# Performance work log

Measured on AMD Instinct MI355X. Metric: run time of the kernel, lower is better.

Reference implementation:

```python
"""Interleaved hybrid decoder trunk: 2 layers, each = macaron half-step SwiGLU FFN -> token mixer -> half-step SwiGLU FFN,
all with DeepNorm post-LayerNorm residuals. Layer i uses mixer (i mod 2): 0 = short gated convolution (LFM2 / Hymba style),
1 = gated linear attention (GLA, chunked, data-dependent low-rank forget gate). 16 learned meta tokens are prepended
before the first layer and dropped at the end.

Inputs:  x (BATCH, SEQ, D_MODEL) float32 plus parameters (see setup_inputs).
Output:  (BATCH, SEQ, D_MODEL).
"""
import jax, jax.numpy as jnp
from jax import lax

D_MODEL = 1024
BATCH = 4
SEQ = 8192
DEPTH = 2

N_META = 16
N_MIXERS = 2
D_FF = 2816
CONV_WIDTH = 3
GLA_HEADS = 4
GLA_DK = D_MODEL // 2
GLA_DV = D_MODEL
GLA_HEAD_K = GLA_DK // GLA_HEADS
GLA_HEAD_V = GLA_DV // GLA_HEADS
GLA_GATE_RANK = 16
GLA_GATE_NORMALIZER = 16.0
GLA_CHUNK = 64
DEEPNORM_ALPHA = (2.0 * DEPTH) ** 0.25
DEEPNORM_BETA = (8.0 * DEPTH) ** -0.25
LN_EPS = 1e-5
RMS_EPS = 1e-6
N_CONV_LAYERS = (DEPTH + 1) // 2
N_GLA_LAYERS = DEPTH // 2


def layer_norm(x, gain, bias):
    xf = x.astype(jnp.float32)
    mu = jnp.mean(xf, axis=-1, keepdims=True)
    var = jnp.mean(jnp.square(xf - mu), axis=-1, keepdims=True)
    y = (xf - mu) * lax.rsqrt(var + LN_EPS) * gain.astype(jnp.float32) + bias.astype(jnp.float32)
    return y.astype(x.dtype)


def swiglu_ffn(h, w_in, w_out):
    gate, up = jnp.split(h @ w_in, 2, axis=-1)
    return (jax.nn.silu(gate) * up) @ w_out


def short_conv_mixer(h, w_in, w_conv, w_out):
    bgate, cgate, u = jnp.split(h @ w_in, 3, axis=-1)
    u = cgate * u
    L = u.shape[1]
    up = jnp.pad(u, ((0, 0), (CONV_WIDTH - 1, 0), (0, 0)))
    conv = w_conv[0] * up[:, 0:L]
    for tap in range(1, CONV_WIDTH):
        conv = conv + w_conv[tap] * up[:, tap:tap + L]
    return (bgate * conv) @ w_out


def gla_mixer(h, w_in, w_gate_up, b_gate, norm_w, w_out):
    bsz, L, _ = h.shape
    f32 = jnp.float32
    splits = [GLA_DK, 2 * GLA_DK, 2 * GLA_DK + GLA_DV, 2 * GLA_DK + 2 * GLA_DV]
    q, k, v, g, gz = jnp.split(h @ w_in, splits, axis=-1)
    log_a = jax.nn.log_sigmoid((gz @ w_gate_up + b_gate).astype(f32)) / GLA_GATE_NORMALIZER
    q = q.astype(f32) * (GLA_HEAD_K ** -0.5)
    k = k.astype(f32)
    v = v.astype(f32)
    pad = (-L) % GLA_CHUNK
    padw = ((0, 0), (pad, 0), (0, 0))
    q, k, v, log_a = (jnp.pad(t, padw) for t in (q, k, v, log_a))
    Lp = L + pad
    nc = Lp // GLA_CHUNK

    def to_chunks(t, d):
        return t.reshape(bsz, nc, GLA_CHUNK, GLA_HEADS, d).transpose(1, 0, 3, 2, 4)

    q = to_chunks(q, GLA_HEAD_K)
    k = to_chunks(k, GLA_HEAD_K)
    v = to_chunks(v, GLA_HEAD_V)
    b = jnp.cumsum(to_chunks(log_a, GLA_HEAD_K), axis=3)
    b_ref = b[:, :, :, GLA_CHUNK // 2:GLA_CHUNK // 2 + 1, :]
    b_last = b[:, :, :, -1:, :]
    scores = jnp.einsum('nbhik,nbhjk->nbhij', q * jnp.exp(b - b_ref), k * jnp.exp(b_ref - b))
    causal = jnp.tril(jnp.ones((GLA_CHUNK, GLA_CHUNK), dtype=bool))
    scores = jnp.where(causal, scores, 0.0)
    o_intra = jnp.einsum('nbhij,nbhjv->nbhiv', scores, v)
    q_inter = q * jnp.exp(b)
    k_state = k * jnp.exp(b_last - b)
    decay = jnp.exp(b_last[:, :, :, 0, :])

    def step(state, xs):
        qi, ks, vi, dec = xs
        o = jnp.einsum('bhck,bhkv->bhcv', qi, state)
        state = dec[..., None] * state + jnp.einsum('bhck,bhcv->bhkv', ks, vi)
        return state, o

    s0 = jnp.zeros((bsz, GLA_HEADS, GLA_HEAD_K, GLA_HEAD_V), f32)
    _, o_inter = lax.scan(step, s0, (q_inter, k_state, v, decay))
    o = (o_intra + o_inter).transpose(1, 0, 3, 2, 4).reshape(bsz, Lp, GLA_HEADS, GLA_HEAD_V)[:, pad:]
    o = o * lax.rsqrt(jnp.mean(jnp.square(o), axis=-1, keepdims=True) + RMS_EPS) * norm_w.astype(f32)
    o = o.reshape(bsz, L, GLA_DV).astype(h.dtype) * jax.nn.silu(g)
    return o @ w_out


def setup_inputs(seed: int = 0) -> dict:
    key = jax.random.key(seed)
    ks = jax.random.split(key, 16)
    nrm = jax.random.normal
    D, F = D_MODEL, D_FF
    gla_in_width = 2 * GLA_DK + 2 * GLA_DV + GLA_GATE_RANK
    return {
        "x": nrm(ks[0], (BATCH, SEQ, D), jnp.float32),
        "meta_tokens": nrm(ks[1], (N_META, D), jnp.float32),
        "ln_gain": 1.0 + 0.02 * nrm(ks[2], (DEPTH, 3, D), jnp.float32),
        "ln_bias": 0.02 * nrm(ks[3], (DEPTH, 3, D), jnp.float32),
        "ffn_w_in": nrm(ks[4], (DEPTH, 2, D, 2 * F), jnp.float32) * D ** -0.5,
        "ffn_w_out": nrm(ks[5], (DEPTH, 2, F, D), jnp.float32) * (F ** -0.5 * DEEPNORM_BETA),
        "conv_w_in": nrm(ks[6], (N_CONV_LAYERS, D, 3 * D), jnp.float32) * D ** -0.5,
        "conv_w": nrm(ks[7], (N_CONV_LAYERS, CONV_WIDTH, D), jnp.float32) * CONV_WIDTH ** -0.5,
        "conv_w_out": nrm(ks[8], (N_CONV_LAYERS, D, D), jnp.float32) * (D ** -0.5 * DEEPNORM_BETA),
        "gla_w_in": nrm(ks[9], (N_GLA_LAYERS, D, gla_in_width), jnp.float32) * D ** -0.5,
        "gla_w_gate_up": nrm(ks[10], (N_GLA_LAYERS, GLA_GATE_RANK, GLA_DK), jnp.float32) * GLA_GATE_RANK ** -0.5,
        "gla_b_gate": 0.01 * nrm(ks[11], (N_GLA_LAYERS, GLA_DK), jnp.float32),
        "gla_norm_w": 1.0 + 0.02 * nrm(ks[12], (N_GLA_LAYERS, GLA_HEAD_V), jnp.float32),
        "gla_w_out": nrm(ks[13], (N_GLA_LAYERS, GLA_DV, D), jnp.float32) * (GLA_DV ** -0.5 * DEEPNORM_BETA),
    }


def reference(x, meta_tokens, ln_gain, ln_bias, ffn_w_in, ffn_w_out, conv_w_in, conv_w, conv_w_out,
              gla_w_in, gla_w_gate_up, gla_b_gate, gla_norm_w, gla_w_out):
    bsz = x.shape[0]
    meta = jnp.broadcast_to(meta_tokens[None].astype(x.dtype), (bsz, N_META, D_MODEL))
    h = jnp.concatenate([meta, x], axis=1)
    for i in range(DEPTH):
        h = layer_norm(DEEPNORM_ALPHA * h + 0.5 * swiglu_ffn(h, ffn_w_in[i, 0], ffn_w_out[i, 0]),
                       ln_gain[i, 0], ln_bias[i, 0])
        j = i // N_MIXERS
        if i % N_MIXERS == 0:
            mix = short_conv_mixer(h, conv_w_in[j], conv_w[j], conv_w_out[j])
        else:
            mix = gla_mixer(h, gla_w_in[j], gla_w_gate_up[j], gla_b_gate[j], gla_norm_w[j], gla_w_out[j])
        h = layer_norm(DEEPNORM_ALPHA * h + mix, ln_gain[i, 1], ln_bias[i, 1])
        h = layer_norm(DEEPNORM_ALPHA * h + 0.5 * swiglu_ffn(h, ffn_w_in[i, 1], ffn_w_out[i, 1]),
                       ln_gain[i, 2], ln_bias[i, 2])
    return h[:, N_META:]
```

## Files before the change

### kernel.hip

```cpp
#include <hip/hip_runtime.h>
#include <hip/hip_cooperative_groups.h>
#include <cstdio>
#include <cstdint>
namespace cg = cooperative_groups;

namespace pg8 {
#define PG8_LAS __attribute__((address_space(3)))
typedef unsigned short bf16_t;
typedef short bf16x8 __attribute__((ext_vector_type(8)));
typedef float f32x4 __attribute__((ext_vector_type(4)));
typedef unsigned u32x4 __attribute__((ext_vector_type(4)));
typedef unsigned u32x2 __attribute__((ext_vector_type(2)));
constexpr int BM = 256, BK = 64, HALF = 128, HTB = HALF * BK * 2  , STAGE_BYTES = 8 * HTB, NXCD = 8, WGM = 8;

__host__ __device__ __forceinline__ int lds_byte(int r, int c) { const int st = (r >> 4) * 2 + (c >> 5), rr = r & 15, cc = c & 31, ob = rr * 64 + cc * 2; return st * 1024 + (ob ^ (((ob >> 9) & 1) << 5)); }
__host__ __device__ __forceinline__ void stage_rc(int b, int& R, int& C) { const int st = b / 1024, sb = b % 1024, swz = sb ^ (((sb >> 9) & 1) << 5); R = (st >> 1) * 16 + swz / 64; C = (st & 1) * 32 + (swz % 64) / 2; }
__host__ __device__ __forceinline__ int perm32(int rho) { const int n = rho >> 4, i = rho & 15; return 8 * (i >> 2) + 4 * n + (i & 3); }

struct Unit { int pm, pn; };
struct Gemm { const bf16_t* A; const bf16_t* Bt; int M, N, K; };

struct StaticOrder {
    int nM, nN, nwg, G, c, rev = 0, pm0 = 0;
    __host__ __device__ void init(int M, int N, int G_, int c_) { nM = M / BM; nN = N / BM; nwg = nM * nN; G = G_; c = c_; }
    __host__ __device__ bool next(int i, Unit& u) const {
        const long L = (long)i * G + c; if (L >= nwg) return false;
        int wgid = rev ? nwg - 1 - (int)L : (int)L;
        { const int q = nwg / NXCD, r = nwg % NXCD, xcd = wgid % NXCD, off = wgid / NXCD; wgid = (xcd < r ? xcd * (q + 1) : r * (q + 1) + (xcd - r) * q) + off; }
        const int nig = WGM * nN, gid = wgid / nig, fm = gid * WGM, gsz = (nM - fm) < WGM ? (nM - fm) : WGM;
        u.pm = fm + ((wgid % nig) % gsz); u.pn = (wgid % nig) / gsz; if (pm0) u.pm &= 7; return true;
    }
    __device__ __forceinline__ void a_ready(const Unit&) const {}
    __device__ __forceinline__ void done(const Unit&) const {}
};

__device__ __forceinline__ unsigned cvt_pk_bf16(float lo, float hi) { unsigned r; asm volatile("v_cvt_pk_bf16_f32 %0, %1, %2" : "=v"(r) : "v"(lo), "v"(hi)); return r; }
__device__ __forceinline__ float silu_f(float x) { return x * __builtin_amdgcn_rcpf(1.0f + __builtin_amdgcn_exp2f(-1.44269504089f * x)); }
__device__ __forceinline__ u32x4 pack8(const f32x4 a, const f32x4 b) { u32x4 w; w.x = cvt_pk_bf16(a[0], a[1]); w.y = cvt_pk_bf16(a[2], a[3]); w.z = cvt_pk_bf16(b[0], b[1]); w.w = cvt_pk_bf16(b[2], b[3]); return w; }

constexpr int MROWS_REAL = 32768;

struct EpiSwiGLU {
    static constexpr bool PERM = true, AFTER_DRAIN = false;
    bf16_t* O; int ldc;
    __device__ __forceinline__ void operator()(const f32x4 (&acc)[2][2][4][2], const Unit& u, int wr, int wc, int fr, int fq) const {
        const int row0 = u.pm * BM + wr * 64 + fr, col0 = u.pn * HALF + wc * 32 + 8 * fq;
#pragma unroll
        for (int ai = 0; ai < 2; ++ai)
#pragma unroll
            for (int m = 0; m < 4; ++m) {
                bf16_t* rowp = O + (size_t)(row0 + ai * HALF + m * 16) * ldc + col0;
                f32x4 a0, a1;
#pragma unroll
                for (int j = 0; j < 4; ++j) { a0[j] = silu_f(acc[ai][0][m][0][j]) * acc[ai][1][m][0][j]; a1[j] = silu_f(acc[ai][0][m][1][j]) * acc[ai][1][m][1][j]; }
                *(u32x4*)rowp = pack8(a0, a1);
            }
    }
};

struct EpiResid {
    static constexpr bool PERM = false, AFTER_DRAIN = false;
    const float* Rreal; const float* Rmeta; float* Oreal; float* Ometa; const float* stats; const float* gain; const float* bias; float alpha, scale; int light = 0;
    __device__ __forceinline__ void operator()(const f32x4 (&acc)[2][2][4][2], const Unit& u, int wr, int wc, int fr, int fq) const {
        const float* src = Rreal + (size_t)u.pm * BM * 1024;
        float* dst = Oreal + (size_t)u.pm * BM * 1024;
        const int r0 = wr * 64 + fr, col0 = u.pn * BM + wc * 32 + 4 * fq;
        float mean[2][4], rstd[2][4];
#pragma unroll
        for (int ai = 0; ai < 2; ++ai)
#pragma unroll
            for (int m = 0; m < 4; ++m) {
                mean[ai][m] = 0.f; rstd[ai][m] = 1.f;
                if (stats) { const float2 s = *(const float2*)(stats + (size_t)(u.pm * BM + r0 + ai * HALF + m * 16) * 2); mean[ai][m] = s.x; rstd[ai][m] = s.y; }
            }
#pragma unroll
        for (int bj = 0; bj < 2; ++bj)
#pragma unroll
            for (int n = 0; n < 2; ++n) {
                const int c = col0 + bj * HALF + n * 16;
                f32x4 gv = (f32x4){1.f, 1.f, 1.f, 1.f}, bv = (f32x4){0.f, 0.f, 0.f, 0.f};
                if (stats) { gv = *(const f32x4*)(gain + c); bv = *(const f32x4*)(bias + c); }
#pragma unroll
                for (int ai = 0; ai < 2; ++ai)
#pragma unroll
                    for (int m = 0; m < 4; ++m) {
                        const size_t off = (size_t)(r0 + ai * HALF + m * 16) * 1024 + c;
                        const f32x4 x = light ? (f32x4){0.f, 0.f, 0.f, 0.f} : *(const f32x4*)(src + off);
                        const f32x4 h = (x - mean[ai][m]) * rstd[ai][m] * gv + bv;
                        *(f32x4*)(dst + off) = h * alpha + acc[ai][bj][m][n] * scale;
                    }
                asm volatile("" ::: "memory");
            }
    }
};

struct EpiConvIn {
    static constexpr bool PERM = true, AFTER_DRAIN = false;
    bf16_t* CU; bf16_t* BG;
    __device__ __forceinline__ void operator()(const f32x4 (&acc)[2][2][4][2], const Unit& u, int wr, int wc, int fr, int fq) const {
        const int row0 = u.pm * BM + wr * 64 + fr;
        if (u.pn < 8) {
            const int col0 = u.pn * HALF + wc * 32 + 8 * fq;
#pragma unroll
            for (int ai = 0; ai < 2; ++ai)
#pragma unroll
                for (int m = 0; m < 4; ++m) {
                    bf16_t* rowp = CU + (size_t)(row0 + ai * HALF + m * 16) * 1024 + col0;
                    *(u32x4*)rowp = pack8(acc[ai][0][m][0] * acc[ai][1][m][0], acc[ai][0][m][1] * acc[ai][1][m][1]);
                }
        } else {
            const int col0 = (u.pn - 8) * BM + wc * 32 + 8 * fq;
#pragma unroll
            for (int ai = 0; ai < 2; ++ai)
#pragma unroll
                for (int m = 0; m < 4; ++m) {
                    bf16_t* rowp = BG + (size_t)(row0 + ai * HALF + m * 16) * 1024 + col0;
#pragma unroll
                    for (int bj = 0; bj < 2; ++bj) *(u32x4*)(rowp + bj * HALF) = pack8(acc[ai][bj][m][0], acc[ai][bj][m][1]);
                }
        }
    }
};

struct EpiGlaIn {
    static constexpr bool PERM = true, AFTER_DRAIN = false;
    bf16_t* Q; bf16_t* Kk; bf16_t* V; bf16_t* G; float* GZ; float qscale;
    __device__ __forceinline__ void operator()(const f32x4 (&acc)[2][2][4][2], const Unit& u, int wr, int wc, int fr, int fq) const {
        const int row0 = u.pm * BM + wr * 64 + fr;
        bf16_t* base; int ld, colt; float sc = 1.f; bool act = false;
        if (u.pn < 2) { base = Q; ld = 512; colt = u.pn * BM; sc = qscale; }
        else if (u.pn < 4) { base = Kk; ld = 512; colt = (u.pn - 2) * BM; }
        else if (u.pn < 8) { base = V; ld = 1024; colt = (u.pn - 4) * BM; }
        else { base = G; ld = 1024; colt = (u.pn - 8) * BM; act = true; }
        const int col0 = colt + wc * 32 + 8 * fq;
#pragma unroll
        for (int ai = 0; ai < 2; ++ai)
#pragma unroll
            for (int m = 0; m < 4; ++m) {
                bf16_t* rowp = base + (size_t)(row0 + ai * HALF + m * 16) * ld + col0;
#pragma unroll
                for (int bj = 0; bj < 2; ++bj) {
                    f32x4 v0 = acc[ai][bj][m][0] * sc, v1 = acc[ai][bj][m][1] * sc;
                    if (act) {
#pragma unroll
                        for (int j = 0; j < 4; ++j) { v0[j] = silu_f(v0[j]); v1[j] = silu_f(v1[j]); }
                    }
                    *(u32x4*)(rowp + bj * HALF) = pack8(v0, v1);
                }
            }
    }
};

template <class Epi, class Sched, bool ALIGN_EPI = false, bool SP2 = false>
__device__ __forceinline__ void gemm_phase(PG8_LAS unsigned char* lds, const Gemm g, const Sched& S, const Epi& E) {
    int tid_ = threadIdx.x; asm volatile("" : "+v"(tid_));
    const int tid = tid_, wid = __builtin_amdgcn_readfirstlane(tid >> 6), lane = tid & 63, wr = wid >> 2, wc = wid & 3, fr = lane & 15, fq = lane >> 4;
    const int K = g.K, nt = K / BK;
    unsigned voffA[2], voffB[2];
#pragma unroll
    for (int i = 0; i < 2; ++i) { int R, C; stage_rc(tid * 16 + i * 8192, R, C); const int Rb = Epi::PERM ? ((R & ~31) + perm32(R & 31)) : R;
        voffA[i] = (unsigned)(R * K + C) * 2u; voffB[i] = (unsigned)(Rb * K + C) * 2u; }
    const size_t kstep = (size_t)(BK * 2);
    const size_t hstep = (size_t)HALF * K * 2;
    const size_t tstep = 2 * hstep;
    const unsigned ldsw = (unsigned)wid * 1024u;
    const int aoff = lds_byte(wr * 64 + fr, fq * 8), boff = lds_byte(wc * 32 + fr, fq * 8);
#define PG8_SA(b, h) (((b) * 2 + (h)) * HTB)
#define PG8_SB(b, h) ((4 + (b) * 2 + (h)) * HTB)
#define PG8_STAGE(bufoff, gbase, voff) do { _Pragma("unroll") for (int _i = 0; _i < 2; ++_i) \
        __builtin_amdgcn_global_load_lds((const unsigned*)((const char*)(gbase) + (voff)[_i]), (PG8_LAS unsigned*)(lds + (bufoff) + ldsw + _i * 8192), 16, 0, 0); } while (0)
#define PG8_LDA(dst, b, h) do { _Pragma("unroll") for (int m = 0; m < 4; ++m) _Pragma("unroll") for (int k = 0; k < 2; ++k) dst[m][k] = *(const PG8_LAS bf16x8*)(lds + PG8_SA(b, h) + aoff + m * 2048 + k * 1024); } while (0)
#define PG8_LDB(dst, b, h) do { _Pragma("unroll") for (int n = 0; n < 2; ++n) _Pragma("unroll") for (int k = 0; k < 2; ++k) dst[n][k] = *(const PG8_LAS bf16x8*)(lds + PG8_SB(b, h) + boff + n * 2048 + k * 1024); } while (0)
#define PG8_MMA(ai, bj, At, Bt) do { __builtin_amdgcn_s_setprio(1); _Pragma("unroll") for (int m = 0; m < 4; ++m) _Pragma("unroll") for (int n = 0; n < 2; ++n) _Pragma("unroll") for (int k = 0; k < 2; ++k) \
        acc[ai][bj][m][n] = __builtin_amdgcn_mfma_f32_16x16x32_bf16(Bt[n][k], At[m][k], acc[ai][bj][m][n], 0, 0, 0); __builtin_amdgcn_s_setprio(0); } while (0)
#define PG8_WAIT_V(n) asm volatile("s_waitcnt vmcnt(" #n ")" ::: "memory")
#define PG8_WAIT_L(n) asm volatile("s_waitcnt lgkmcnt(" #n ")" ::: "memory")
#define PG8_BAR __builtin_amdgcn_s_barrier()
#define PG8_SCHED __builtin_amdgcn_sched_barrier(0)
    Unit cur, nxt; int ui = 0;
    if (!S.next(0, cur)) return;
    f32x4 acc[2][2][4][2];
#pragma unroll
    for (int a = 0; a < 2; ++a)
#pragma unroll
        for (int b = 0; b < 2; ++b)
#pragma unroll
            for (int m = 0; m < 4; ++m)
#pragma unroll
                for (int n = 0; n < 2; ++n) acc[a][b][m][n] = (f32x4){0.f, 0.f, 0.f, 0.f};
    bf16x8 At[4][2], B0[2][2], B1[2][2];
    const char* cA = (const char*)g.A + (size_t)cur.pm * tstep; const char* cB = (const char*)g.Bt + (size_t)cur.pn * tstep;
    S.a_ready(cur);
    if constexpr (SP2) {
        PG8_STAGE(PG8_SB(0, 0), cB, voffB); PG8_STAGE(PG8_SB(0, 1), cB + hstep, voffB); PG8_STAGE(PG8_SA(0, 0), cA, voffA); PG8_STAGE(PG8_SA(0, 1), cA + hstep, voffA);
        if (wr == 1) PG8_BAR;
        PG8_WAIT_V(2); PG8_BAR;
        PG8_STAGE(PG8_SB(1, 0), cB + kstep, voffB); PG8_STAGE(PG8_SA(1, 0), cA + kstep, voffA); PG8_STAGE(PG8_SB(1, 1), cB + hstep + kstep, voffB);
        PG8_WAIT_V(6); PG8_BAR;
    } else {
        PG8_STAGE(PG8_SB(0, 0), cB, voffB); PG8_STAGE(PG8_SA(0, 0), cA, voffA); PG8_STAGE(PG8_SB(0, 1), cB + hstep, voffB); PG8_STAGE(PG8_SA(0, 1), cA + hstep, voffA);
        if (wr == 1) PG8_BAR;
        PG8_WAIT_V(4); PG8_BAR;
        PG8_STAGE(PG8_SB(1, 0), cB + kstep, voffB); PG8_STAGE(PG8_SA(1, 0), cA + kstep, voffA); PG8_STAGE(PG8_SB(1, 1), cB + hstep + kstep, voffB);
        PG8_WAIT_V(6); PG8_BAR;
    }
    for (;;) {
        const bool has_next = S.next(ui + 1, nxt);
        const char* nA = has_next ? (const char*)g.A + (size_t)nxt.pm * tstep : cA; const char* nB = has_next ? (const char*)g.Bt + (size_t)nxt.pn * tstep : cB;
        for (int t = 0; t < nt; t += 2) {
            const bool last = (t == nt - 2);
            const char* a1 = cA + (size_t)(t + 1) * kstep;
            const char* a2 = last ? nA : cA + (size_t)(t + 2) * kstep; const char* b2 = last ? nB : cB + (size_t)(t + 2) * kstep;
            const char* a3 = a2 + kstep; const char* b3 = b2 + kstep;
            if (last && has_next) S.a_ready(nxt);
            if constexpr (SP2) {
            PG8_LDB(B0, 0, 0); PG8_LDB(B1, 0, 1); PG8_SCHED; PG8_LDA(At, 0, 0); PG8_STAGE(PG8_SA(1, 1), a1 + hstep, voffA);
            PG8_WAIT_V(8); PG8_WAIT_L(0); PG8_BAR; PG8_MMA(0, 0, At, B0); PG8_MMA(0, 1, At, B1); PG8_BAR; PG8_SCHED;
            PG8_LDA(At, 0, 1); PG8_STAGE(PG8_SB(0, 0), b2, voffB); PG8_STAGE(PG8_SB(0, 1), b2 + hstep, voffB); PG8_STAGE(PG8_SA(0, 0), a2, voffA);
            PG8_WAIT_V(8); PG8_WAIT_L(0); PG8_BAR; PG8_MMA(1, 0, At, B0); PG8_MMA(1, 1, At, B1); PG8_BAR; PG8_SCHED;
            PG8_LDB(B0, 1, 0); PG8_LDB(B1, 1, 1); PG8_SCHED; PG8_LDA(At, 1, 0); PG8_STAGE(PG8_SA(0, 1), a2 + hstep, voffA);
            PG8_WAIT_V(8); PG8_WAIT_L(0); PG8_BAR; PG8_MMA(0, 0, At, B0); PG8_MMA(0, 1, At, B1); PG8_BAR; PG8_SCHED;
            PG8_LDA(At, 1, 1); PG8_STAGE(PG8_SB(1, 0), b3, voffB); PG8_STAGE(PG8_SB(1, 1), b3 + hstep, voffB); PG8_STAGE(PG8_SA(1, 0), a3, voffA);
            PG8_WAIT_V(8); PG8_WAIT_L(0); PG8_BAR; PG8_MMA(1, 0, At, B0); PG8_MMA(1, 1, At, B1); PG8_BAR; PG8_SCHED;
            } else {
            PG8_LDB(B0, 0, 0); PG8_SCHED; PG8_LDA(At, 0, 0); PG8_STAGE(PG8_SA(1, 1), a1 + hstep, voffA);
            PG8_WAIT_L(8); PG8_BAR; PG8_WAIT_L(0); PG8_MMA(0, 0, At, B0); PG8_BAR; PG8_SCHED;
            PG8_LDB(B1, 0, 1); PG8_STAGE(PG8_SB(0, 0), b2, voffB);
            PG8_BAR; PG8_WAIT_L(0); PG8_MMA(0, 1, At, B1); PG8_BAR;
            PG8_LDA(At, 0, 1); PG8_STAGE(PG8_SA(0, 0), a2, voffA);
            PG8_BAR; PG8_WAIT_L(0); PG8_MMA(1, 0, At, B0); PG8_BAR; PG8_SCHED;
            PG8_STAGE(PG8_SB(0, 1), b2 + hstep, voffB);
            PG8_WAIT_V(6); PG8_BAR; PG8_MMA(1, 1, At, B1); PG8_BAR;
            PG8_LDB(B0, 1, 0); PG8_SCHED; PG8_LDA(At, 1, 0); PG8_STAGE(PG8_SA(0, 1), a2 + hstep, voffA);
            PG8_WAIT_L(8); PG8_BAR; PG8_WAIT_L(0); PG8_MMA(0, 0, At, B0); PG8_BAR; PG8_SCHED;
            PG8_LDB(B1, 1, 1); PG8_STAGE(PG8_SB(1, 0), b3, voffB);
            PG8_BAR; PG8_WAIT_L(0); PG8_MMA(0, 1, At, B1); PG8_BAR;
            PG8_LDA(At, 1, 1); PG8_STAGE(PG8_SA(1, 0), a3, voffA);
            PG8_BAR; PG8_WAIT_L(0); PG8_MMA(1, 0, At, B0); PG8_BAR; PG8_SCHED;
            PG8_STAGE(PG8_SB(1, 1), b3 + hstep, voffB);
            PG8_WAIT_V(6); PG8_BAR; PG8_MMA(1, 1, At, B1); PG8_BAR;
            }
        }
        if constexpr (ALIGN_EPI) { if (wr == 0) PG8_BAR; }
        if constexpr (!Epi::AFTER_DRAIN) { E(acc, cur, wr, wc, fr, fq); S.done(cur); }
        if (!has_next) break;
#pragma unroll
        for (int a = 0; a < 2; ++a)
#pragma unroll
            for (int b = 0; b < 2; ++b)
#pragma unroll
                for (int m = 0; m < 4; ++m)
#pragma unroll
                    for (int n = 0; n < 2; ++n) acc[a][b][m][n] = (f32x4){0.f, 0.f, 0.f, 0.f};
        cur = nxt; cA = nA; cB = nB; ++ui;
        if constexpr (ALIGN_EPI) { if (wr == 1) PG8_BAR; }
    }
    PG8_WAIT_V(0);
    if constexpr (!ALIGN_EPI) { if (wr == 0) PG8_BAR; }
    PG8_BAR;
    if constexpr (Epi::AFTER_DRAIN) { E.fused(acc, cur, wr, wc, fr, fq, lds, wid, lane); S.done(cur); }
#undef PG8_SA
#undef PG8_SB
#undef PG8_STAGE
#undef PG8_LDA
#undef PG8_LDB
#undef PG8_MMA
#undef PG8_WAIT_V
#undef PG8_WAIT_L
#undef PG8_BAR
#undef PG8_SCHED
}
}

#define LAS __attribute__((address_space(3)))
typedef unsigned short bf16;
typedef float f32x4 __attribute__((ext_vector_type(4)));
typedef short bf16x8 __attribute__((ext_vector_type(8)));
typedef short s16x4 __attribute__((ext_vector_type(4)));
typedef unsigned u32x4 __attribute__((ext_vector_type(4)));
typedef unsigned u32x2 __attribute__((ext_vector_type(2)));

constexpr int D = 1024, FF = 2816, SEQ = 8192, NB = 4, NMETA = 16;
constexpr int MREAL = NB * SEQ;
constexpr int MMETA0 = MREAL;
constexpr int MPAD = MREAL + 256;
constexpr int NCH = 129;
constexpr int GLA_NIN = 3328;
constexpr float LN_EPS = 1e-5f, RMS_EPS = 1e-6f;
constexpr float ALPHA = 1.41421356237f;

constexpr size_t al256(size_t x) { return (x + 255) & ~(size_t)255; }
constexpr size_t SZ_WFI = (size_t)2 * FF * D * 2, SZ_WFO = (size_t)D * FF * 2;
constexpr size_t WS_WFI = 0;
constexpr size_t WS_WFO = WS_WFI + 4 * SZ_WFI;
constexpr size_t WS_WCI = WS_WFO + 4 * SZ_WFO;
constexpr size_t WS_WCO = WS_WCI + (size_t)3072 * D * 2;
constexpr size_t WS_WGI = WS_WCO + (size_t)D * D * 2;
constexpr size_t WS_WGO = WS_WGI + (size_t)GLA_NIN * D * 2;
constexpr size_t WS_HB = WS_WGO + (size_t)D * D * 2;
constexpr size_t WS_XM = WS_HB + (size_t)MPAD * D * 2;
constexpr size_t WS_METAR = WS_XM + (size_t)256 * D * 4;
constexpr size_t WS_STATS = WS_METAR + (size_t)256 * D * 4;
constexpr size_t WS_BIG = al256(WS_STATS + (size_t)MPAD * 8);
constexpr size_t SZ_ROWBF = (size_t)MPAD * D * 2;
constexpr size_t BIG_ACT = 0;
constexpr size_t BIG_BG = 0, BIG_CU = SZ_ROWBF;
constexpr size_t BIG_Q = 0, BIG_K = SZ_ROWBF / 2, BIG_V = SZ_ROWBF, BIG_G = 2 * SZ_ROWBF, BIG_GZ = 3 * SZ_ROWBF;
constexpr size_t BIG_U = al256(BIG_GZ + (size_t)MPAD * 16 * 4);
constexpr size_t BIG_DEC = BIG_U + (size_t)NCH * 16 * 32768 * 2;
constexpr size_t BIG_END = BIG_DEC + (size_t)NCH * 16 * 128 * 4;
constexpr size_t WS_BAR = al256(WS_BIG + BIG_END);
constexpr size_t WS_BAR_BYTES = 16384;
constexpr size_t WS_END = WS_BAR + WS_BAR_BYTES;
static_assert((size_t)MPAD * FF * 2 <= BIG_END, "act fits");

constexpr int LDS_BYTES = 147456;

struct Params {
    const float* x; const float* meta; const float* ln_gain; const float* ln_bias; const float* ffn_w_in; const float* ffn_w_out;
    const float* conv_w_in; const float* conv_w; const float* conv_w_out; const float* gla_w_in; const float* gla_w_up; const float* gla_b_gate;
    const float* gla_norm_w; const float* gla_w_out; float* out; unsigned char* ws;
};

__device__ __forceinline__ unsigned f2bf(float f) { unsigned u = __builtin_bit_cast(unsigned, f); return (u + 0x7fffu + ((u >> 16) & 1u)) >> 16; }
__device__ __forceinline__ unsigned pk2(float lo, float hi) { return pg8::cvt_pk_bf16(lo, hi); }
__device__ __forceinline__ float bf_lo(unsigned w) { return __builtin_bit_cast(float, w << 16); }
__device__ __forceinline__ float bf_hi(unsigned w) { return __builtin_bit_cast(float, w & 0xffff0000u); }
__device__ __forceinline__ float wave_sum(float v) {
#pragma unroll
    for (int o = 1; o < 64; o <<= 1) v += __shfl_xor(v, o);
    return v;
}
#define LDS_WAIT() asm volatile("s_waitcnt lgkmcnt(0)" ::: "memory")

__device__ __forceinline__ void p0_transpose_item(const float* W, int K, int ldw, int scol, int nvalid, bf16* WT, int n0d, int k0, LAS float* scr, int lane) {
    float tv[32];
#pragma unroll
    for (int i = 0; i < 32; ++i) { const int kk = 2 * i + (lane >> 5), j = lane & 31; tv[i] = (j < nvalid) ? W[(size_t)(k0 + kk) * ldw + scol + j] : 0.f; }
#pragma unroll
    for (int i = 0; i < 32; ++i) { const int kk = 2 * i + (lane >> 5), j = lane & 31; scr[kk * 33 + j] = tv[i]; }
    LDS_WAIT(); asm volatile("" ::: "memory");
    const int c = lane & 7;
#pragma unroll
    for (int jj = 0; jj < 4; ++jj) { const int n = (lane >> 3) + 8 * jj; const LAS float* s = scr + (8 * c) * 33 + n;
        u32x4 o; o.x = pk2(s[0 * 33], s[1 * 33]); o.y = pk2(s[2 * 33], s[3 * 33]); o.z = pk2(s[4 * 33], s[5 * 33]); o.w = pk2(s[6 * 33], s[7 * 33]);
        *(u32x4*)(WT + (size_t)(n0d + n) * K + k0 + 8 * c) = o; }
    LDS_WAIT(); asm volatile("" ::: "memory");
}
__device__ __forceinline__ void p0_matrix(const float* W, int K, int Nsrc, int Ndst, int mode, bf16* WT, LAS float* scr, int lane, int item) {
    const int nblk = Ndst / 32, kb = item / nblk, nb = item % nblk, n0d = nb * 32, k0 = kb * 64;
    int scol = n0d, nvalid = 32;
    if (mode == 1) { const int pn = n0d >> 8, j = n0d & 255; scol = (j < 128) ? 128 * pn + j : FF + 128 * pn + (j - 128); }
    else if (mode == 2) { const int pn = n0d >> 8, j = n0d & 255; scol = (pn < 8) ? ((j < 128) ? 1024 + 128 * pn + j : 2048 + 128 * pn + (j - 128)) : 256 * (pn - 8) + j; }
    else if (mode == 3) { nvalid = Nsrc - n0d; nvalid = nvalid < 0 ? 0 : (nvalid > 32 ? 32 : nvalid); if (nvalid == 0) scol = 0; }
    p0_transpose_item(W, K, Nsrc, scol, nvalid, WT, n0d, k0, scr, lane);
}
__device__ __forceinline__ void p0_prologue(const Params& p, LAS unsigned char* lds, int gw, int NGW, int wave, int lane) {
    LAS float* scr = (LAS float*)(lds + wave * 16384);
    unsigned char* ws = p.ws;
    constexpr int I_FI = (D / 64) * (2 * FF / 32), I_FO = (FF / 64) * (D / 32), I_CI = (D / 64) * (3072 / 32), I_SQ = (D / 64) * (D / 32), I_GI = (D / 64) * (GLA_NIN / 32);
    constexpr int NITEMS = 4 * I_FI + 4 * I_FO + I_CI + I_SQ + I_GI + I_SQ;
    for (int it = gw; it < NITEMS; it += NGW) {
        int r = it;
        if (r < 4 * I_FI) { const int l = r / I_FI; p0_matrix(p.ffn_w_in + (size_t)l * D * 2 * FF, D, 2 * FF, 2 * FF, 1, (bf16*)(ws + WS_WFI + l * SZ_WFI), scr, lane, r % I_FI); continue; } r -= 4 * I_FI;
        if (r < 4 * I_FO) { const int l = r / I_FO; p0_matrix(p.ffn_w_out + (size_t)l * FF * D, FF, D, D, 0, (bf16*)(ws + WS_WFO + l * SZ_WFO), scr, lane, r % I_FO); continue; } r -= 4 * I_FO;
        if (r < I_CI) { p0_matrix(p.conv_w_in, D, 3072, 3072, 2, (bf16*)(ws + WS_WCI), scr, lane, r); continue; } r -= I_CI;
        if (r < I_SQ) { p0_matrix(p.conv_w_out, D, D, D, 0, (bf16*)(ws + WS_WCO), scr, lane, r); continue; } r -= I_SQ;
        if (r < I_GI) { p0_matrix(p.gla_w_in, D, 3088, GLA_NIN, 3, (bf16*)(ws + WS_WGI), scr, lane, r); continue; } r -= I_GI;
        p0_matrix(p.gla_w_out, D, D, D, 0, (bf16*)(ws + WS_WGO), scr, lane, r);
    }
    bf16* HB = (bf16*)(ws + WS_HB); float* METAR = (float*)(ws + WS_METAR);
    for (int m0 = gw; m0 < MREAL + NMETA; m0 += 4 * NGW) {
        f32x4 v[4][4];
#pragma unroll
        for (int r = 0; r < 4; ++r) { const int m = m0 + r * NGW;
            if (m < MREAL + NMETA) { const float* src = (m < MREAL) ? p.x + (size_t)m * D : p.meta + (size_t)(m - MREAL) * D;
#pragma unroll
                for (int j = 0; j < 4; ++j) v[r][j] = ((const f32x4*)src)[lane + 64 * j]; } }
#pragma unroll
        for (int r = 0; r < 4; ++r) { const int m = m0 + r * NGW;
            if (m < MREAL + NMETA) {
                unsigned long long* o8 = (unsigned long long*)(HB + (size_t)m * D) + lane;
#pragma unroll
                for (int j = 0; j < 4; ++j) {
                    o8[64 * j] = (unsigned long long)pk2(v[r][j][0], v[r][j][1]) | ((unsigned long long)pk2(v[r][j][2], v[r][j][3]) << 32);
                    if (m >= MREAL) ((f32x4*)(METAR + (size_t)(m - MREAL) * D))[lane + 64 * j] = v[r][j];
                } } }
    }
}

template <bool FINAL>
__device__ __forceinline__ void ln_phase(const float* Zreal, const float* Zmeta, const float* gain, const float* bias, bf16* HB, float* stats, float* out, int gw, int NGW, int lane) {
    f32x4 g[4], bb[4];
#pragma unroll
    for (int j = 0; j < 4; ++j) { g[j] = ((const f32x4*)gain)[lane + 64 * j]; bb[j] = ((const f32x4*)bias)[lane + 64 * j]; }
    const int nrows = FINAL ? MREAL : MREAL + NMETA;
    for (int m0 = gw; m0 < nrows; m0 += 4 * NGW) {
        f32x4 v[4][4];
#pragma unroll
        for (int r = 0; r < 4; ++r) { const int m = m0 + r * NGW;
            if (m < nrows) { const float* zr = (m < MREAL) ? Zreal + (size_t)m * D : Zmeta + (size_t)(m - MREAL) * D;
#pragma unroll
                for (int j = 0; j < 4; ++j) v[r][j] = ((const f32x4*)zr)[lane + 64 * j]; }
            else {
#pragma unroll
                for (int j = 0; j < 4; ++j) v[r][j] = (f32x4){0.f, 0.f, 0.f, 0.f}; } }
#pragma unroll
        for (int r = 0; r < 4; ++r) { const int m = m0 + r * NGW;
            float s = 0.f;
#pragma unroll
            for (int j = 0; j < 4; ++j) s += (v[r][j][0] + v[r][j][1]) + (v[r][j][2] + v[r][j][3]);
            const float mean = wave_sum(s) * (1.f / D); float s2 = 0.f;
#pragma unroll
            for (int j = 0; j < 4; ++j) { const f32x4 d = v[r][j] - mean; s2 += (d[0] * d[0] + d[1] * d[1]) + (d[2] * d[2] + d[3] * d[3]); }
            const float rstd = 1.0f / sqrtf(wave_sum(s2) * (1.f / D) + LN_EPS);
            if (m < nrows) {
                if (FINAL) {
#pragma unroll
                    for (int j = 0; j < 4; ++j) ((f32x4*)(out + (size_t)m * D))[lane + 64 * j] = (v[r][j] - mean) * rstd * g[j] + bb[j];
                } else {
                    if (lane == 0) { stats[(size_t)m * 2] = mean; stats[(size_t)m * 2 + 1] = rstd; }
                    unsigned long long* o8 = (unsigned long long*)(HB + (size_t)m * D) + lane;
#pragma unroll
                    for (int j = 0; j < 4; ++j) { const f32x4 y = (v[r][j] - mean) * rstd * g[j] + bb[j]; o8[64 * j] = (unsigned long long)pk2(y[0], y[1]) | ((unsigned long long)pk2(y[2], y[3]) << 32); }
                }
            }
        }
    }
}

__device__ __forceinline__ int conv_pred(int m, int k) {
    if (m < MREAL) { const int t = m & (SEQ - 1); return (t >= k) ? m - k : MMETA0 + (NMETA + t - k); }
    const int j = m - MMETA0; return (j >= k) ? m - k : -1;
}
__device__ __forceinline__ void conv_mix_phase(const bf16* BG, const bf16* CU, const float* cw, bf16* VO, int gw, int NGW, int lane) {
    const int nrows = MREAL + NMETA;
    const u32x4 z4 = (u32x4){0u, 0u, 0u, 0u};
    float wt[3][16];
#pragma unroll
    for (int k = 0; k < 3; ++k)
#pragma unroll
        for (int j = 0; j < 2; ++j)
#pragma unroll
            for (int q = 0; q < 2; ++q) { const f32x4 t = *(const f32x4*)(cw + k * D + 8 * (lane + 64 * j) + 4 * q);
                wt[k][8 * j + 4 * q] = t[0]; wt[k][8 * j + 4 * q + 1] = t[1]; wt[k][8 * j + 4 * q + 2] = t[2]; wt[k][8 * j + 4 * q + 3] = t[3]; }
    for (int m0 = gw; m0 < nrows; m0 += 2 * NGW) {
        u32x4 b4[2][2], x0[2][2], x1[2][2], x2[2][2];
#pragma unroll
        for (int r = 0; r < 2; ++r) { const int m = m0 + r * NGW; const bool ok = m < nrows;
            const int p1 = ok ? conv_pred(m, 1) : -1, p2 = ok ? conv_pred(m, 2) : -1;
#pragma unroll
            for (int j = 0; j < 2; ++j) { const int c0 = 8 * (lane + 64 * j);
                b4[r][j] = ok ? *(const u32x4*)(BG + (size_t)m * D + c0) : z4; x0[r][j] = ok ? *(const u32x4*)(CU + (size_t)m * D + c0) : z4;
                x1[r][j] = (p1 >= 0) ? *(const u32x4*)(CU + (size_t)p1 * D + c0) : z4; x2[r][j] = (p2 >= 0) ? *(const u32x4*)(CU + (size_t)p2 * D + c0) : z4; } }
#pragma unroll
        for (int r = 0; r < 2; ++r) { const int m = m0 + r * NGW;
            if (m < nrows) {
#pragma unroll
                for (int j = 0; j < 2; ++j) { u32x4 o;
#pragma unroll
                    for (int q = 0; q < 4; ++q) { const int e = 8 * j + 2 * q;
                        const float lo = bf_lo(b4[r][j][q]) * (wt[0][e] * bf_lo(x2[r][j][q]) + wt[1][e] * bf_lo(x1[r][j][q]) + wt[2][e] * bf_lo(x0[r][j][q]));
                        const float hi = bf_hi(b4[r][j][q]) * (wt[0][e + 1] * bf_hi(x2[r][j][q]) + wt[1][e + 1] * bf_hi(x1[r][j][q]) + wt[2][e + 1] * bf_hi(x0[r][j][q]));
                        o[q] = pk2(lo, hi); }
                    *(u32x4*)(VO + (size_t)m * D + 8 * (lane + 64 * j)) = o; } } }
    }
}

constexpr int GL_B = 0, GL_GZ = 33792, GL_TOT = 37888, GL_RED = 39936, GL_K = 41984, GL_QS = 59392, GL_QI = 76800, GL_V = 94208, GL_P = 128000;
constexpr int BSTR = 132, KSTR = 136, VSTR = 264, PSTR = 72;
static_assert(GL_P + 64 * PSTR * 2 <= LDS_BYTES, "gla lds");
__device__ __forceinline__ int gla_row(int b, int n, int c) { return n ? b * SEQ + (n - 1) * 64 + c : (c >= 48 ? MMETA0 + (c - 48) : -1); }
__device__ __forceinline__ s16x4 tr_read(unsigned a) { s16x4 r; asm volatile("ds_read_b64_tr_b16 %0, %1\n\ts_waitcnt lgkmcnt(0)" : "=&v"(r) : "v"(a) : "memory"); return r; }
__device__ __forceinline__ bf16x8 tr_frag(unsigned a0, unsigned a1) { const s16x4 lo = tr_read(a0), hi = tr_read(a1); return __builtin_shufflevector(lo, hi, 0, 1, 2, 3, 4, 5, 6, 7); }
__device__ __forceinline__ unsigned lds_u32(const LAS void* p) { return (unsigned)(uintptr_t)p; }
__device__ __forceinline__ void tr_frag_x2(unsigned a0, unsigned a1, bf16x8 (&f)[2]) {
    s16x4 l0, l1, h0, h1;
    asm volatile("ds_read_b64_tr_b16 %0, %4\n\tds_read_b64_tr_b16 %1, %4 offset:32\n\tds_read_b64_tr_b16 %2, %5\n\tds_read_b64_tr_b16 %3, %5 offset:32\n\ts_waitcnt lgkmcnt(0)"
                 : "=&v"(l0), "=&v"(l1), "=&v"(h0), "=&v"(h1) : "v"(a0), "v"(a1) : "memory");
    f[0] = __builtin_shufflevector(l0, h0, 0, 1, 2, 3, 4, 5, 6, 7); f[1] = __builtin_shufflevector(l1, h1, 0, 1, 2, 3, 4, 5, 6, 7);
}
__device__ __forceinline__ void tr_frag_x8(unsigned a0, unsigned a1, bf16x8 (&f)[8]) {
    s16x4 l0, l1, l2, l3, l4, l5, l6, l7, h0, h1, h2, h3, h4, h5, h6, h7;
    asm volatile("ds_read_b64_tr_b16 %0, %16\n\tds_read_b64_tr_b16 %1, %16 offset:32\n\tds_read_b64_tr_b16 %2, %16 offset:64\n\tds_read_b64_tr_b16 %3, %16 offset:96\n\t"
                 "ds_read_b64_tr_b16 %4, %16 offset:128\n\tds_read_b64_tr_b16 %5, %16 offset:160\n\tds_read_b64_tr_b16 %6, %16 offset:192\n\tds_read_b64_tr_b16 %7, %16 offset:224\n\t"
                 "ds_read_b64_tr_b16 %8, %17\n\tds_read_b64_tr_b16 %9, %17 offset:32\n\tds_read_b64_tr_b16 %10, %17 offset:64\n\tds_read_b64_tr_b16 %11, %17 offset:96\n\t"
                 "ds_read_b64_tr_b16 %12, %17 offset:128\n\tds_read_b64_tr_b16 %13, %17 offset:160\n\tds_read_b64_tr_b16 %14, %17 offset:192\n\tds_read_b64_tr_b16 %15, %17 offset:224\n\ts_waitcnt lgkmcnt(0)"
                 : "=&v"(l0), "=&v"(l1), "=&v"(l2), "=&v"(l3), "=&v"(l4), "=&v"(l5), "=&v"(l6), "=&v"(l7), "=&v"(h0), "=&v"(h1), "=&v"(h2), "=&v"(h3), "=&v"(h4), "=&v"(h5), "=&v"(h6), "=&v"(h7)
                 : "v"(a0), "v"(a1) : "memory");
    f[0] = __builtin_shufflevector(l0, h0, 0, 1, 2, 3, 4, 5, 6, 7); f[1] = __builtin_shufflevector(l1, h1, 0, 1, 2, 3, 4, 5, 6, 7);
    f[2] = __builtin_shufflevector(l2, h2, 0, 1, 2, 3, 4, 5, 6, 7); f[3] = __builtin_shufflevector(l3, h3, 0, 1, 2, 3, 4, 5, 6, 7);
    f[4] = __builtin_shufflevector(l4, h4, 0, 1, 2, 3, 4, 5, 6, 7); f[5] = __builtin_shufflevector(l5, h5, 0, 1, 2, 3, 4, 5, 6, 7);
    f[6] = __builtin_shufflevector(l6, h6, 0, 1, 2, 3, 4, 5, 6, 7); f[7] = __builtin_shufflevector(l7, h7, 0, 1, 2, 3, 4, 5, 6, 7);
}

constexpr int GLA_UNITS = (NCH - 1) * 16 + 4;
__device__ __forceinline__ void gla_unit(int idx, int& n, int& b, int& h) { if (idx < (NCH - 1) * 16) { n = 1 + (idx >> 4); b = (idx & 15) >> 2; h = idx & 3; } else { n = 0; b = 0; h = idx - (NCH - 1) * 16; } }
__device__ __forceinline__ void gla_cumdecay(LAS unsigned char* lds, const f32x4 gzv, const float (&w)[16], float bia, int n, int tid) {
    LAS float* sB = (LAS float*)(lds + GL_B); LAS float* sGZ = (LAS float*)(lds + GL_GZ); LAS float* sTot = (LAS float*)(lds + GL_TOT);
    if (tid < 256) *(LAS f32x4*)(sGZ + (tid >> 2) * 16 + (tid & 3) * 4) = gzv;
    const int kd = tid & 127, grp = tid >> 7;
    __syncthreads();
    float loc[16]; float run = 0.f;
#pragma unroll
    for (int i = 0; i < 16; ++i) {
        const int c = grp * 16 + i;
        float z = bia;
#pragma unroll
        for (int r4 = 0; r4 < 4; ++r4) { const f32x4 gv = *(const LAS f32x4*)(sGZ + c * 16 + r4 * 4); z += gv[0] * w[r4 * 4] + gv[1] * w[r4 * 4 + 1] + gv[2] * w[r4 * 4 + 2] + gv[3] * w[r4 * 4 + 3]; }
        float la = (fminf(z, 0.f) - __logf(1.0f + __expf(-fabsf(z)))) * (1.0f / 16.0f);
        if (n == 0 && c < 48) la = 0.f;
        run += la; loc[i] = run;
    }
    sTot[grp * 128 + kd] = run;
    __syncthreads();
    float off = 0.f;
#pragma unroll
    for (int g2 = 0; g2 < 3; ++g2) off += (g2 < grp) ? sTot[g2 * 128 + kd] : 0.f;
#pragma unroll
    for (int i = 0; i < 16; ++i) sB[(grp * 16 + i) * BSTR + kd] = loc[i] + off;
    __syncthreads();
}
__device__ __forceinline__ void unpack8(const u32x4 w, float (&f)[8]) {
#pragma unroll
    for (int q = 0; q < 4; ++q) { f[2 * q] = bf_lo(w[q]); f[2 * q + 1] = bf_hi(w[q]); }
}
__device__ __forceinline__ u32x4 pack8f(const float (&f)[8]) { u32x4 w; w.x = pk2(f[0], f[1]); w.y = pk2(f[2], f[3]); w.z = pk2(f[4], f[5]); w.w = pk2(f[6], f[7]); return w; }

__device__ __forceinline__ void gla_g1(const Params& p, LAS unsigned char* lds, int tid, int wave, int lane) {
    unsigned char* big = p.ws + WS_BIG;
    const bf16* Kb = (const bf16*)(big + BIG_K); const bf16* Vb = (const bf16*)(big + BIG_V); const float* GZ = (const float*)(big + BIG_GZ);
    bf16* Ub = (bf16*)(big + BIG_U); float* Dec = (float*)(big + BIG_DEC);
    LAS float* sB = (LAS float*)(lds + GL_B); LAS bf16* sK = (LAS bf16*)(lds + GL_K); LAS bf16* sV = (LAS bf16*)(lds + GL_V);
    const int fr = lane & 15, fq = lane >> 4;
    const u32x4 z4 = (u32x4){0u, 0u, 0u, 0u};
    const int kd8 = (tid & 15) * 8, cb = tid >> 4;
    f32x4 gzv; float w[16]; float bia; u32x4 kv[2], vv[4];
#define G1_LOAD(IDX) do { int n_, b_, h_; gla_unit((IDX), n_, b_, h_); gzv = (f32x4){0.f, 0.f, 0.f, 0.f}; \
        if (tid < 256) { const int row = gla_row(b_, n_, tid >> 2); if (row >= 0) gzv = *(const f32x4*)(GZ + (size_t)row * 16 + (tid & 3) * 4); } \
        _Pragma("unroll") for (int r = 0; r < 16; ++r) w[r] = p.gla_w_up[r * 512 + h_ * 128 + (tid & 127)]; \
        bia = p.gla_b_gate[h_ * 128 + (tid & 127)]; \
        _Pragma("unroll") for (int i = 0; i < 2; ++i) { const int row = gla_row(b_, n_, cb + 32 * i); kv[i] = (row >= 0) ? *(const u32x4*)(Kb + (size_t)row * 512 + h_ * 128 + kd8) : z4; } \
        _Pragma("unroll") for (int i = 0; i < 4; ++i) { const int ii = tid + 512 * i, row = gla_row(b_, n_, ii >> 5); vv[i] = (row >= 0) ? *(const u32x4*)(Vb + (size_t)row * D + h_ * 256 + (ii & 31) * 8) : z4; } } while (0)
#ifndef G1_PREFETCH
#define G1_PREFETCH 1
#endif
    if (G1_PREFETCH && (int)blockIdx.x < GLA_UNITS) G1_LOAD(blockIdx.x);
    for (int idx = blockIdx.x; idx < GLA_UNITS; idx += gridDim.x) {
        int n, b, h; gla_unit(idx, n, b, h); const int unit = n * 16 + b * 4 + h;
        if (!G1_PREFETCH) G1_LOAD(idx);
        gla_cumdecay(lds, gzv, w, bia, n, tid);
        {
            float bl[8];
#pragma unroll
            for (int j = 0; j < 8; ++j) bl[j] = sB[63 * BSTR + kd8 + j];
#pragma unroll
            for (int i = 0; i < 2; ++i) { const int c = cb + 32 * i;
                float kf[8]; unpack8(kv[i], kf);
#pragma unroll
                for (int j = 0; j < 8; ++j) kf[j] *= __expf(bl[j] - sB[c * BSTR + kd8 + j]);
                *(LAS u32x4*)(sK + c * KSTR + kd8) = pack8f(kf); }
            if (tid < 128) Dec[(size_t)unit * 128 + tid] = __expf(sB[63 * BSTR + tid]);
#pragma unroll
            for (int i = 0; i < 4; ++i) { const int ii = tid + 512 * i; *(LAS u32x4*)(sV + (ii >> 5) * VSTR + (ii & 31) * 8) = vv[i]; }
        }
        if (G1_PREFETCH) { const int nx = idx + (int)gridDim.x; if (nx < GLA_UNITS) G1_LOAD(nx); }
        __syncthreads();
        f32x4 acc[8][2];
#pragma unroll
        for (int i = 0; i < 8; ++i)
#pragma unroll
            for (int j = 0; j < 2; ++j) acc[i][j] = (f32x4){0.f, 0.f, 0.f, 0.f};
#pragma unroll
        for (int ks = 0; ks < 2; ++ks) {
            const int r0 = 32 * ks + 8 * fq + (fr >> 2), cc = 4 * (fr & 3);
            bf16x8 Y[2];
#pragma unroll
            for (int j = 0; j < 2; ++j) { const int vd0 = 32 * wave + 16 * j; Y[j] = tr_frag(lds_u32(sV + r0 * VSTR + vd0 + cc), lds_u32(sV + (r0 + 4) * VSTR + vd0 + cc)); }
#pragma unroll
            for (int i = 0; i < 8; ++i) { const bf16x8 X = tr_frag(lds_u32(sK + r0 * KSTR + 16 * i + cc), lds_u32(sK + (r0 + 4) * KSTR + 16 * i + cc));
#pragma unroll
                for (int j = 0; j < 2; ++j) acc[i][j] = __builtin_amdgcn_mfma_f32_16x16x32_bf16(X, Y[j], acc[i][j], 0, 0, 0); }
        }
        bf16* Uu = Ub + (size_t)unit * 32768;
#pragma unroll
        for (int i = 0; i < 8; ++i)
#pragma unroll
            for (int j = 0; j < 2; ++j) { const int vd = 32 * wave + 16 * j + fr, kd = 16 * i + 4 * fq;
                u32x2 wv; wv.x = pk2(acc[i][j][0], acc[i][j][1]); wv.y = pk2(acc[i][j][2], acc[i][j][3]);
                *(u32x2*)(Uu + vd * 128 + kd) = wv; }
        __syncthreads();
    }
}

__device__ __forceinline__ void gla_g2(const Params& p, int tid) {
    unsigned char* big = p.ws + WS_BIG;
    bf16* Ub = (bf16*)(big + BIG_U); const float* Dec = (const float*)(big + BIG_DEC);
    for (int g = blockIdx.x * 512 + tid; g < 16 * 8192; g += gridDim.x * 512) {
        const int bh = g >> 13, e4 = (g & 8191) * 4, kd = e4 & 127;
        float S0, S1, S2, S3;
        { const size_t unit = (size_t)(bh & 3); const u32x2 u0 = *(const u32x2*)(Ub + unit * 32768 + e4); S0 = bf_lo(u0.x); S1 = bf_hi(u0.x); S2 = bf_lo(u0.y); S3 = bf_hi(u0.y); }
        for (int n0 = 1; n0 < NCH; n0 += 8) {
            u32x2 uu[8]; f32x4 dd[8];
#pragma unroll
            for (int i = 0; i < 8; ++i) { const size_t unit = (size_t)(n0 + i) * 16 + bh;
                uu[i] = *(const u32x2*)(Ub + unit * 32768 + e4); dd[i] = *(const f32x4*)(Dec + unit * 128 + kd); }
#pragma unroll
            for (int i = 0; i < 8; ++i) { const size_t unit = (size_t)(n0 + i) * 16 + bh;
                u32x2 wv; wv.x = pk2(S0, S1); wv.y = pk2(S2, S3); *(u32x2*)(Ub + unit * 32768 + e4) = wv;
                S0 = dd[i][0] * S0 + bf_lo(uu[i].x); S1 = dd[i][1] * S1 + bf_hi(uu[i].x); S2 = dd[i][2] * S2 + bf_lo(uu[i].y); S3 = dd[i][3] * S3 + bf_hi(uu[i].y); }
        }
    }
}

__device__ __forceinline__ void gla_g3(const Params& p, LAS unsigned char* lds, int tid, int wave, int lane) {
    unsigned char* big = p.ws + WS_BIG;
    const bf16* Qb = (const bf16*)(big + BIG_Q); const bf16* Kb = (const bf16*)(big + BIG_K); const bf16* Vb = (const bf16*)(big + BIG_V); const bf16* Gb = (const bf16*)(big + BIG_G);
    const float* GZ = (const float*)(big + BIG_GZ); const bf16* Sb = (const bf16*)(big + BIG_U); bf16* Ob = (bf16*)(p.ws + WS_HB);
    LAS float* sB = (LAS float*)(lds + GL_B); LAS float* sRed = (LAS float*)(lds + GL_RED);
    LAS bf16* sK = (LAS bf16*)(lds + GL_K); LAS bf16* sQs = (LAS bf16*)(lds + GL_QS); LAS bf16* sQi = (LAS bf16*)(lds + GL_QI); LAS bf16* sV = (LAS bf16*)(lds + GL_V); LAS bf16* sP = (LAS bf16*)(lds + GL_P);
    const int fr = lane & 15, fq = lane >> 4;
    const u32x4 z4 = (u32x4){0u, 0u, 0u, 0u};
    for (int idx = blockIdx.x; idx < GLA_UNITS; idx += gridDim.x) {
        int n, b, h; gla_unit(idx, n, b, h); const int unit = n * 16 + b * 4 + h;
        f32x4 gzv = (f32x4){0.f, 0.f, 0.f, 0.f};
        if (tid < 256) { const int row = gla_row(b, n, tid >> 2); if (row >= 0) gzv = *(const f32x4*)(GZ + (size_t)row * 16 + (tid & 3) * 4); }
        float w[16];
#pragma unroll
        for (int r = 0; r < 16; ++r) w[r] = p.gla_w_up[r * 512 + h * 128 + (tid & 127)];
        const float bia = p.gla_b_gate[h * 128 + (tid & 127)];
        const int kd8 = (tid & 15) * 8, cb = tid >> 4;
        u32x4 qv[2], kv[2], vv[4];
#pragma unroll
        for (int i = 0; i < 2; ++i) { const int row = gla_row(b, n, cb + 32 * i);
            qv[i] = (row >= 0) ? *(const u32x4*)(Qb + (size_t)row * 512 + h * 128 + kd8) : z4; kv[i] = (row >= 0) ? *(const u32x4*)(Kb + (size_t)row * 512 + h * 128 + kd8) : z4; }
#pragma unroll
        for (int i = 0; i < 4; ++i) { const int ii = tid + 512 * i, row = gla_row(b, n, ii >> 5); vv[i] = (row >= 0) ? *(const u32x4*)(Vb + (size_t)row * D + h * 256 + (ii & 31) * 8) : z4; }
        const bf16* Su = Sb + (size_t)unit * 32768;
        bf16x8 X2[4][2];
        if (n) {
#pragma unroll
            for (int ks = 0; ks < 4; ++ks)
#pragma unroll
                for (int xi = 0; xi < 2; ++xi) X2[ks][xi] = *(const bf16x8*)(Su + (32 * wave + 16 * xi + fr) * 128 + 32 * ks + 8 * fq);
        }
        u32x2 gg[4][2]; f32x4 nw[2];
#pragma unroll
        for (int xi = 0; xi < 2; ++xi) nw[xi] = *(const f32x4*)(p.gla_norm_w + 32 * wave + 16 * xi + 4 * fq);
#pragma unroll
        for (int mi = 0; mi < 4; ++mi) { const int row = gla_row(b, n, 16 * mi + fr);
#pragma unroll
            for (int xi = 0; xi < 2; ++xi) gg[mi][xi] = (row >= 0) ? *(const u32x2*)(Gb + (size_t)row * D + h * 256 + 32 * wave + 16 * xi + 4 * fq) : (u32x2){0u, 0u}; }
        gla_cumdecay(lds, gzv, w, bia, n, tid);
        {
            float br[8];
#pragma unroll
            for (int j = 0; j < 8; ++j) br[j] = sB[32 * BSTR + kd8 + j];
#pragma unroll
            for (int i = 0; i < 2; ++i) { const int c = cb + 32 * i;
                float qf[8], kf[8], qs[8], qi[8]; unpack8(qv[i], qf); unpack8(kv[i], kf);
#pragma unroll
                for (int j = 0; j < 8; ++j) { const float bb = sB[c * BSTR + kd8 + j]; const float e = __expf(bb - br[j]);
                    qs[j] = qf[j] * e; kf[j] = kf[j] * __expf(br[j] - bb); qi[j] = qf[j] * __expf(bb); }
                *(LAS u32x4*)(sQs + c * KSTR + kd8) = pack8f(qs); *(LAS u32x4*)(sK + c * KSTR + kd8) = pack8f(kf); *(LAS u32x4*)(sQi + c * KSTR + kd8) = pack8f(qi); }
#pragma unroll
            for (int i = 0; i < 4; ++i) { const int ii = tid + 512 * i; *(LAS u32x4*)(sV + (ii >> 5) * VSTR + (ii & 31) * 8) = vv[i]; }
        }
        __syncthreads();
        {
            const int ti = wave >> 1;
#pragma unroll
            for (int jj = 0; jj < 2; ++jj) {
                const int tj = 2 * (wave & 1) + jj;
                f32x4 a = (f32x4){0.f, 0.f, 0.f, 0.f};
                if (tj <= ti) {
#pragma unroll
                    for (int ks = 0; ks < 4; ++ks) {
                        const bf16x8 X = *(const LAS bf16x8*)(sK + (tj * 16 + fr) * KSTR + 32 * ks + 8 * fq);
                        const bf16x8 Y = *(const LAS bf16x8*)(sQs + (ti * 16 + fr) * KSTR + 32 * ks + 8 * fq);
                        a = __builtin_amdgcn_mfma_f32_16x16x32_bf16(X, Y, a, 0, 0, 0);
                    }
                }
                const int ci = ti * 16 + fr, cj = tj * 16 + 4 * fq;
                float e0 = (cj + 0 <= ci) ? a[0] : 0.f, e1 = (cj + 1 <= ci) ? a[1] : 0.f, e2 = (cj + 2 <= ci) ? a[2] : 0.f, e3 = (cj + 3 <= ci) ? a[3] : 0.f;
                u32x2 wv; wv.x = pk2(e0, e1); wv.y = pk2(e2, e3);
                *(LAS u32x2*)(sP + ci * PSTR + cj) = wv;
            }
        }
        __syncthreads();
        f32x4 acc[4][2];
#pragma unroll
        for (int mi = 0; mi < 4; ++mi)
#pragma unroll
            for (int xi = 0; xi < 2; ++xi) acc[mi][xi] = (f32x4){0.f, 0.f, 0.f, 0.f};
#pragma unroll
        for (int ks = 0; ks < 2; ++ks) {
            const int r0 = 32 * ks + 8 * fq + (fr >> 2), cc = 4 * (fr & 3);
            bf16x8 X1[2];
#pragma unroll
            for (int xi = 0; xi < 2; ++xi) { const int vd0 = 32 * wave + 16 * xi; X1[xi] = tr_frag(lds_u32(sV + r0 * VSTR + vd0 + cc), lds_u32(sV + (r0 + 4) * VSTR + vd0 + cc)); }
#pragma unroll
            for (int mi = 0; mi < 4; ++mi) { const bf16x8 Y1 = *(const LAS bf16x8*)(sP + (16 * mi + fr) * PSTR + 32 * ks + 8 * fq);
#pragma unroll
                for (int xi = 0; xi < 2; ++xi) acc[mi][xi] = __builtin_amdgcn_mfma_f32_16x16x32_bf16(X1[xi], Y1, acc[mi][xi], 0, 0, 0); }
        }
        if (n) {
#pragma unroll
            for (int ks = 0; ks < 4; ++ks) {
#pragma unroll
                for (int mi = 0; mi < 4; ++mi) { const bf16x8 Y2 = *(const LAS bf16x8*)(sQi + (16 * mi + fr) * KSTR + 32 * ks + 8 * fq);
#pragma unroll
                    for (int xi = 0; xi < 2; ++xi) acc[mi][xi] = __builtin_amdgcn_mfma_f32_16x16x32_bf16(X2[ks][xi], Y2, acc[mi][xi], 0, 0, 0); }
            }
        }
#pragma unroll
        for (int mi = 0; mi < 4; ++mi) { float ss = 0.f;
#pragma unroll
            for (int xi = 0; xi < 2; ++xi) ss += (acc[mi][xi][0] * acc[mi][xi][0] + acc[mi][xi][1] * acc[mi][xi][1]) + (acc[mi][xi][2] * acc[mi][xi][2] + acc[mi][xi][3] * acc[mi][xi][3]);
            ss += __shfl_xor(ss, 16); ss += __shfl_xor(ss, 32);
            if (fq == 0) sRed[wave * 64 + 16 * mi + fr] = ss; }
        __syncthreads();
#pragma unroll
        for (int mi = 0; mi < 4; ++mi) {
            const int c = 16 * mi + fr, row = gla_row(b, n, c);
            float tot = 0.f;
#pragma unroll
            for (int w2 = 0; w2 < 8; ++w2) tot += sRed[w2 * 64 + c];
            const float rinv = 1.0f / sqrtf(tot * (1.0f / 256.0f) + RMS_EPS);
            if (row >= 0) {
#pragma unroll
                for (int xi = 0; xi < 2; ++xi) { const int vd = 32 * wave + 16 * xi + 4 * fq;
                    const float o0 = acc[mi][xi][0] * rinv * nw[xi][0] * bf_lo(gg[mi][xi].x), o1 = acc[mi][xi][1] * rinv * nw[xi][1] * bf_hi(gg[mi][xi].x);
                    const float o2 = acc[mi][xi][2] * rinv * nw[xi][2] * bf_lo(gg[mi][xi].y), o3 = acc[mi][xi][3] * rinv * nw[xi][3] * bf_hi(gg[mi][xi].y);
                    u32x2 wv; wv.x = pk2(o0, o1); wv.y = pk2(o2, o3);
                    *(u32x2*)(Ob + (size_t)row * D + h * 256 + vd) = wv; }
            }
        }
        __syncthreads();
    }
}

typedef __attribute__((address_space(1))) unsigned gu32;
#define XB_TMO      128
#define XB_XCNT(j)  (256  + 64 * (j))
#define XB_XSUB(j)  (1280 + 64 * (j))
#define XB_XGEN(j)  (2304 + 64 * (j))
#define XB_TOP      3328
#define XB_TOPGEN   3392
#define XCD_BAR_WORDS 3456
#define XB_SPIN_CAP (1u << 18)

__device__ __forceinline__ unsigned xb_ld(unsigned* p)              { return __hip_atomic_load(p, __ATOMIC_RELAXED, __HIP_MEMORY_SCOPE_AGENT); }
__device__ __forceinline__ unsigned xb_add(unsigned* p, unsigned v) { return __hip_atomic_fetch_add(p, v, __ATOMIC_RELAXED, __HIP_MEMORY_SCOPE_AGENT); }
__device__ __forceinline__ unsigned xb_xcc_id() { return (unsigned)__builtin_amdgcn_s_getreg((3 << 11) | 20) & 0xFu; }
#define XB_SPIN(cond, bar) do { unsigned _sp = 0; while (cond) { __builtin_amdgcn_s_sleep(1); \
    if ((++_sp & 255u) == 0u) { if (xb_ld(&(bar)[XB_TMO])) break; if (_sp > XB_SPIN_CAP) { atomicAdd(&(bar)[XB_TMO], 1u); break; } } } } while (0)

struct XcdBarrier {
    unsigned* bar; unsigned x;
    volatile LAS unsigned* st;
};

__device__ __forceinline__ XcdBarrier xcd_barrier_post(unsigned* bar, volatile LAS unsigned* st) {
    XcdBarrier b; b.bar = bar; b.x = xb_xcc_id(); b.st = st;
    if (threadIdx.x == 0) (void)xb_add(&bar[XB_XCNT(b.x)], 1u);
    return b;
}
__device__ __forceinline__ void xcd_barrier_complete(unsigned* bar, unsigned x, unsigned& nloc, unsigned& nx) {
    const unsigned G = gridDim.x * gridDim.y * gridDim.z;
    unsigned sum, cnt, mine, sp = 0u;
    for (;;) {
        sum = 0u; cnt = 0u; mine = 0u;
#pragma unroll
        for (unsigned j = 0; j < 16; ++j) { const unsigned c = xb_ld(&bar[XB_XCNT(j)]); sum += c; cnt += (c > 0u) ? 1u : 0u; mine = (j == x) ? c : mine; }
        if (sum == G) break;
        __builtin_amdgcn_s_sleep(1);
        if ((++sp & 255u) == 0u) { if (xb_ld(&bar[XB_TMO])) break; if (sp > XB_SPIN_CAP) { atomicAdd(&bar[XB_TMO], 1u); break; } }
    }
    nloc = mine > 0u ? mine : 1u; nx = cnt > 0u ? cnt : 1u;
}

__device__ __forceinline__ void xcd_barrier(const XcdBarrier& b) {
    asm volatile("s_waitcnt vmcnt(0)" ::: "memory");
    __syncthreads();
    if (threadIdx.x == 0) {
        unsigned* bar = b.bar;
        __builtin_amdgcn_s_waitcnt(0);
        __builtin_amdgcn_fence(__ATOMIC_RELEASE, "agent"); asm volatile("s_waitcnt vmcnt(0)" ::: "memory");
        unsigned nloc = b.st[0], nx = b.st[1];
        if (nloc == 0u) { xcd_barrier_complete(bar, b.x, nloc, nx); b.st[0] = nloc; b.st[1] = nx; }
        const unsigned old = xb_add(&bar[XB_XSUB(b.x)], 1u);
        const unsigned gen = old / nloc;
        if (old + 1u == (gen + 1u) * nloc) {
            __builtin_amdgcn_fence(__ATOMIC_RELEASE, "agent");
            asm volatile("s_waitcnt vmcnt(0)" ::: "memory");
            const unsigned og = xb_add(&bar[XB_TOP], 1u);
            const unsigned tg = og / nx;
            if (og + 1u == (tg + 1u) * nx) xb_add(&bar[XB_TOPGEN], 1u);
            else XB_SPIN(xb_ld(&bar[XB_TOPGEN]) == tg, bar);
            __builtin_amdgcn_fence(__ATOMIC_ACQUIRE, "agent");
            xb_add(&bar[XB_XGEN(b.x)], 1u);
            asm volatile("s_waitcnt vmcnt(0)" ::: "memory");
        } else {
            XB_SPIN(xb_ld(&bar[XB_XGEN(b.x)]) == gen, bar);
            __builtin_amdgcn_fence(__ATOMIC_ACQUIRE, "agent");
            asm volatile("s_waitcnt vmcnt(0)" ::: "memory");
        }
    }
    __syncthreads();
}

__device__ __forceinline__ void mini_gemm(LAS unsigned char* lds, const bf16* A, const bf16* B0, const bf16* B1, int K, int wave, int lane, f32x4& r0, f32x4& r1) {
    const int fr = lane & 15, fq = lane >> 4;
    f32x4 a0 = (f32x4){0.f, 0.f, 0.f, 0.f}, a1 = a0;
    const bf16* ap = A + (size_t)fr * K + 8 * fq; const bf16* b0p = B0 + (size_t)fr * K + 8 * fq; const bf16* b1p = B1 + (size_t)fr * K + 8 * fq;
    for (int ks = wave; ks < K / 32; ks += 8) {
        const bf16x8 af = *(const bf16x8*)(ap + 32 * ks), b0 = *(const bf16x8*)(b0p + 32 * ks), b1 = *(const bf16x8*)(b1p + 32 * ks);
        a0 = __builtin_amdgcn_mfma_f32_16x16x32_bf16(b0, af, a0, 0, 0, 0);
        a1 = __builtin_amdgcn_mfma_f32_16x16x32_bf16(b1, af, a1, 0, 0, 0);
    }
    LAS f32x4* red = (LAS f32x4*)lds;
    red[(wave * 2 + 0) * 64 + lane] = a0; red[(wave * 2 + 1) * 64 + lane] = a1;
    __syncthreads();
    if (wave == 0) {
        r0 = red[lane]; r1 = red[64 + lane];
#pragma unroll
        for (int w = 1; w < 8; ++w) { r0 += red[(w * 2) * 64 + lane]; r1 += red[(w * 2 + 1) * 64 + lane]; }
    }
    __syncthreads();
}
__device__ __forceinline__ u32x2 pack4(const f32x4 v) { u32x2 w; w.x = pk2(v[0], v[1]); w.y = pk2(v[2], v[3]); return w; }
__device__ __forceinline__ void mini_ffn_in(LAS unsigned char* lds, const bf16* HB, const bf16* Wt, bf16* ACT, int t, int wave, int lane) {
    const int pn = t >> 3, j0 = (t & 7) * 16; f32x4 g, u;
    mini_gemm(lds, HB + (size_t)MMETA0 * D, Wt + (size_t)(256 * pn + j0) * D, Wt + (size_t)(256 * pn + 128 + j0) * D, D, wave, lane, g, u);
    if (wave == 0) { f32x4 a;
#pragma unroll
        for (int j = 0; j < 4; ++j) a[j] = pg8::silu_f(g[j]) * u[j];
        *(u32x2*)(ACT + (size_t)(MMETA0 + (lane & 15)) * FF + 16 * t + 4 * (lane >> 4)) = pack4(a); }
}
__device__ __forceinline__ void mini_resid(LAS unsigned char* lds, const bf16* A, int K, const bf16* Wt, const float* src, float* dst, const float* stats, const float* gain, const float* bias, float scale, int t, int wave, int lane) {
    f32x4 r[2];
    mini_gemm(lds, A + (size_t)MMETA0 * K, Wt + (size_t)(32 * t) * K, Wt + (size_t)(32 * t + 16) * K, K, wave, lane, r[0], r[1]);
    if (wave == 0) { const int row = lane & 15; float mean = 0.f, rstd = 1.f;
        if (stats) { mean = stats[(size_t)(MMETA0 + row) * 2]; rstd = stats[(size_t)(MMETA0 + row) * 2 + 1]; }
#pragma unroll
        for (int q = 0; q < 2; ++q) { const int col = 32 * t + 16 * q + 4 * (lane >> 4);
            const f32x4 x = *(const f32x4*)(src + (size_t)row * D + col);
            f32x4 h = x;
            if (stats) h = (x - mean) * rstd * *(const f32x4*)(gain + col) + *(const f32x4*)(bias + col);
            *(f32x4*)(dst + (size_t)row * D + col) = h * ALPHA + r[q] * scale; } }
}
__device__ __forceinline__ void mini_conv_in(LAS unsigned char* lds, const bf16* HB, const bf16* Wt, bf16* CU, bf16* BG, int t, int wave, int lane) {
    f32x4 a, b;
    if (t < 64) { const int pn = t >> 3, j0 = (t & 7) * 16;
        mini_gemm(lds, HB + (size_t)MMETA0 * D, Wt + (size_t)(256 * pn + j0) * D, Wt + (size_t)(256 * pn + 128 + j0) * D, D, wave, lane, a, b);
        if (wave == 0) *(u32x2*)(CU + (size_t)(MMETA0 + (lane & 15)) * D + 16 * t + 4 * (lane >> 4)) = pack4(a * b);
    } else { const int c0 = 16 * (t - 64);
        mini_gemm(lds, HB + (size_t)MMETA0 * D, Wt + (size_t)(2048 + c0) * D, Wt + (size_t)(2048 + c0) * D, D, wave, lane, a, b);
        if (wave == 0) *(u32x2*)(BG + (size_t)(MMETA0 + (lane & 15)) * D + c0 + 4 * (lane >> 4)) = pack4(a); }
}
__device__ __forceinline__ void mini_gla_in(LAS unsigned char* lds, const bf16* HB, const bf16* Wt, bf16* Q, bf16* Kk, bf16* V, bf16* G, float qscale, int t, int wave, int lane) {
    f32x4 r[2];
    mini_gemm(lds, HB + (size_t)MMETA0 * D, Wt + (size_t)(32 * t) * D, Wt + (size_t)(32 * t + 16) * D, D, wave, lane, r[0], r[1]);
    if (wave == 0) { const size_t row = MMETA0 + (lane & 15);
#pragma unroll
        for (int q = 0; q < 2; ++q) { const int c = 32 * t + 16 * q + 4 * (lane >> 4); f32x4 v = r[q];
            if (c < 512) *(u32x2*)(Q + row * 512 + c) = pack4(v * qscale);
            else if (c < 1024) *(u32x2*)(Kk + row * 512 + (c - 512)) = pack4(v);
            else if (c < 2048) *(u32x2*)(V + row * D + (c - 1024)) = pack4(v);
            else {
#pragma unroll
                for (int j = 0; j < 4; ++j) v[j] = pg8::silu_f(v[j]);
                *(u32x2*)(G + row * D + (c - 2048)) = pack4(v); } } }
}
__device__ __forceinline__ void gz_phase(const bf16* HB, const bf16* Wgz, float* GZ, int gw, int NGW, int lane) {
    const int fr = lane & 15, fq = lane >> 4;
    for (int rb = gw; rb < MREAL / 16 + 1; rb += NGW) {
        const size_t row0 = (size_t)rb * 16;
        const bf16* ap = HB + (row0 + fr) * D + 8 * fq; const bf16* bp = Wgz + (size_t)fr * D + 8 * fq;
        f32x4 a0 = (f32x4){0.f, 0.f, 0.f, 0.f}, a1 = a0;
#pragma unroll 4
        for (int ks = 0; ks < D / 32; ks += 2) {
            a0 = __builtin_amdgcn_mfma_f32_16x16x32_bf16(*(const bf16x8*)(bp + 32 * ks), *(const bf16x8*)(ap + 32 * ks), a0, 0, 0, 0);
            a1 = __builtin_amdgcn_mfma_f32_16x16x32_bf16(*(const bf16x8*)(bp + 32 * ks + 32), *(const bf16x8*)(ap + 32 * ks + 32), a1, 0, 0, 0);
        }
        *(f32x4*)(GZ + (row0 + fr) * 16 + 4 * fq) = a0 + a1;
    }
}


#ifndef REP_G1
#define REP_G1 1
#endif
#ifndef REV_G2
#define REV_G2 0
#endif
#ifndef REP_PM0
#define REP_PM0 0
#endif
#ifndef REP_LIGHT
#define REP_LIGHT 0
#endif
#ifndef REP_G2
#define REP_G2 0
#endif
#ifndef REP_LN
#define REP_LN 1
#endif
#ifndef REP_GLA
#define REP_GLA 1
#endif
#ifndef REP_SYNC
#define REP_SYNC 0
#endif
#ifndef REP_MIX
#define REP_MIX 1
#endif
template <class Epi>
__device__ __forceinline__ void run_gemm(LAS unsigned char* lds, const bf16* A, const bf16* Bt, int N, int K, const Epi& E, int rev = 0, int pm0 = 0) {
    pg8::Gemm g{A, Bt, MREAL, N, K}; pg8::StaticOrder S; S.init(MREAL, N, (int)gridDim.x, (int)blockIdx.x); S.rev = rev; S.pm0 = pm0;
    pg8::gemm_phase<Epi, pg8::StaticOrder, true, true>(lds, g, S, E);
}

__global__ void __launch_bounds__(512, 2) fwd_megakernel(Params p) {
    extern __shared__ __attribute__((aligned(16))) unsigned char lds_raw[];
    LAS unsigned char* lds = (LAS unsigned char*)lds_raw;
    cg::grid_group grid = cg::this_grid();
    if (threadIdx.x < 16) ((LAS unsigned*)(lds + LDS_BYTES - 64))[threadIdx.x] = 0u;
    __syncthreads();
    const XcdBarrier xbar = xcd_barrier_post((unsigned*)(p.ws + WS_BAR), (volatile LAS unsigned*)(lds + LDS_BYTES - 64));
#define GSYNC() xcd_barrier(xbar)
    grid.sync();
    const int tid0 = threadIdx.x;
#define FRESH_IDS() int tid = tid0; asm volatile("" : "+v"(tid)); const int lane = tid & 63, wave = __builtin_amdgcn_readfirstlane(tid >> 6); const int gw = vcu * 8 + wave
    const int G = gridDim.x, bx = blockIdx.x;
    const int vcu = (G % 8 == 0) ? (bx % 8) * (G / 8) + bx / 8 : bx;
    const int NGW = G * 8;
    unsigned char* ws = p.ws; unsigned char* big = ws + WS_BIG;
    bf16* HB = (bf16*)(ws + WS_HB); float* XM = (float*)(ws + WS_XM); float* METAR = (float*)(ws + WS_METAR); float* STATS = (float*)(ws + WS_STATS);
    bf16* ACT = (bf16*)(big + BIG_ACT);

#ifndef NO_P0
    { FRESH_IDS(); p0_prologue(p, lds, gw, NGW, wave, lane); }
#endif
    GSYNC();

    int lnk = 0;
#pragma clang loop unroll(disable)
    for (int blk = 0; blk < 4; ++blk) {
        {
            { FRESH_IDS(); if (bx < 176) mini_ffn_in(lds, HB, (const bf16*)(ws + WS_WFI + (size_t)blk * SZ_WFI), ACT, bx, wave, lane); }
            pg8::EpiSwiGLU E1{ACT, FF};
            for (int rep = 0; rep < REP_G1; ++rep) run_gemm(lds, HB, (const bf16*)(ws + WS_WFI + (size_t)blk * SZ_WFI), 2 * FF, D, E1);
            GSYNC();
            pg8::EpiResid E2;
            if (lnk == 0) E2 = pg8::EpiResid{p.x, METAR, p.out, XM, nullptr, nullptr, nullptr, ALPHA, 0.5f};
            else E2 = pg8::EpiResid{p.out, XM, p.out, XM, STATS, p.ln_gain + (lnk - 1) * D, p.ln_bias + (lnk - 1) * D, ALPHA, 0.5f};
            { FRESH_IDS(); if (bx >= 64 && bx < 96) mini_resid(lds, ACT, FF, (const bf16*)(ws + WS_WFO + (size_t)blk * SZ_WFO), lnk == 0 ? METAR : XM, XM, E2.stats, E2.gain, E2.bias, 0.5f, bx - 64, wave, lane); }
            for (int rep = 0; rep < REP_G2; ++rep) { pg8::EpiResid E3 = E2; E3.Oreal = (float*)(big + BIG_U); E3.light = REP_LIGHT; run_gemm(lds, ACT, (const bf16*)(ws + WS_WFO + (size_t)blk * SZ_WFO), D, FF, E3, 0, REP_PM0); }
            run_gemm(lds, ACT, (const bf16*)(ws + WS_WFO + (size_t)blk * SZ_WFO), D, FF, E2, REV_G2);
            GSYNC();
            if (blk == 3) { FRESH_IDS(); ln_phase<true>(p.out, XM, p.ln_gain + 5 * D, p.ln_bias + 5 * D, nullptr, nullptr, p.out, gw, NGW, lane); break; }
            for (int rep = 0; rep < REP_LN; ++rep) { FRESH_IDS(); ln_phase<false>(p.out, XM, p.ln_gain + lnk * D, p.ln_bias + lnk * D, HB, STATS, nullptr, gw, NGW, lane); } ++lnk;
            for (int rep = 0; rep < REP_SYNC; ++rep) GSYNC();
            GSYNC();
        }
        if (blk == 0 || blk == 2) {
            const bf16* Wo;
            if (blk == 0) {
                { FRESH_IDS(); if (bx < 128) mini_conv_in(lds, HB, (const bf16*)(ws + WS_WCI), (bf16*)(big + BIG_CU), (bf16*)(big + BIG_BG), bx, wave, lane); }
                pg8::EpiConvIn Ec{(bf16*)(big + BIG_CU), (bf16*)(big + BIG_BG)};
                run_gemm(lds, HB, (const bf16*)(ws + WS_WCI), 3072, D, Ec);
                GSYNC();
#ifndef NO_CM
                for (int rep = 0; rep < REP_MIX; ++rep) { FRESH_IDS(); conv_mix_phase((const bf16*)(big + BIG_BG), (const bf16*)(big + BIG_CU), p.conv_w, HB, gw, NGW, lane); }
#endif
                GSYNC();
                Wo = (const bf16*)(ws + WS_WCO);
            } else {
                { FRESH_IDS(); gz_phase(HB, (const bf16*)(ws + WS_WGI) + (size_t)3072 * D, (float*)(big + BIG_GZ), gw, NGW, lane);
                  if (bx >= 128 && bx < 224) mini_gla_in(lds, HB, (const bf16*)(ws + WS_WGI), (bf16*)(big + BIG_Q), (bf16*)(big + BIG_K), (bf16*)(big + BIG_V), (bf16*)(big + BIG_G), 0.08838834764831845f, bx - 128, wave, lane); }
                pg8::EpiGlaIn Eg{(bf16*)(big + BIG_Q), (bf16*)(big + BIG_K), (bf16*)(big + BIG_V), (bf16*)(big + BIG_G), (float*)(big + BIG_GZ), 0.08838834764831845f};
                run_gemm(lds, HB, (const bf16*)(ws + WS_WGI), 3072, D, Eg);
                GSYNC();
#ifndef NO_G1
                for (int rep = 0; rep < REP_GLA; ++rep) { FRESH_IDS(); gla_g1(p, lds, tid, wave, lane); }
#endif
                GSYNC();
#ifndef NO_G2
                { FRESH_IDS(); gla_g2(p, tid); }
#endif
                GSYNC();
#ifndef NO_G3
                for (int rep = 0; rep < REP_GLA; ++rep) { FRESH_IDS(); gla_g3(p, lds, tid, wave, lane); }
#endif
                GSYNC();
                Wo = (const bf16*)(ws + WS_WGO);
            }
            pg8::EpiResid Eo{p.out, XM, p.out, XM, STATS, p.ln_gain + (lnk - 1) * D, p.ln_bias + (lnk - 1) * D, ALPHA, 1.0f};
            { FRESH_IDS(); if (bx >= 32 && bx < 64) mini_resid(lds, HB, D, Wo, XM, XM, STATS, Eo.gain, Eo.bias, 1.0f, bx - 32, wave, lane); }
            run_gemm(lds, HB, Wo, D, D, Eo);
            GSYNC();
            for (int rep = 0; rep < REP_LN; ++rep) { FRESH_IDS(); ln_phase<false>(p.out, XM, p.ln_gain + lnk * D, p.ln_bias + lnk * D, HB, STATS, nullptr, gw, NGW, lane); } ++lnk;
            for (int rep = 0; rep < REP_SYNC; ++rep) GSYNC();
            GSYNC();
        }
    }
}

extern "C" void kernel_launch(void* const* d_in, const int* in_sizes, int n_in, void* d_out, int out_size, void* d_ws, size_t ws_size, hipStream_t stream) {
    static int grid_blocks = 0;
    if (grid_blocks == 0) {
        if (n_in != 14 || out_size != MREAL * D || ws_size < WS_END) { fprintf(stderr, "kernel_launch: unexpected shapes: n_in %d out %d ws %zu (need %zu)\n", n_in, out_size, ws_size, (size_t)WS_END); grid_blocks = -1; return; }
        int dev = 0, cus = 0, per_cu = 0;
        hipGetDevice(&dev); hipDeviceGetAttribute(&cus, hipDeviceAttributeMultiprocessorCount, dev);
        if (hipFuncSetAttribute((const void*)fwd_megakernel, hipFuncAttributeMaxDynamicSharedMemorySize, LDS_BYTES) != hipSuccess) { fprintf(stderr, "kernel_launch: hipFuncSetAttribute failed\n"); grid_blocks = -1; return; }
        if (hipOccupancyMaxActiveBlocksPerMultiprocessor(&per_cu, (const void*)fwd_megakernel, 512, LDS_BYTES) != hipSuccess || per_cu < 1) { fprintf(stderr, "kernel_launch: occupancy query says %d\n", per_cu); per_cu = 1; }
        (void)hipGetLastError();
        grid_blocks = cus * 1;
    }
    if (grid_blocks < 0) return;
    Params p{};
    p.x = (const float*)d_in[0]; p.meta = (const float*)d_in[1]; p.ln_gain = (const float*)d_in[2]; p.ln_bias = (const float*)d_in[3];
    p.ffn_w_in = (const float*)d_in[4]; p.ffn_w_out = (const float*)d_in[5]; p.conv_w_in = (const float*)d_in[6]; p.conv_w = (const float*)d_in[7];
    p.conv_w_out = (const float*)d_in[8]; p.gla_w_in = (const float*)d_in[9]; p.gla_w_up = (const float*)d_in[10]; p.gla_b_gate = (const float*)d_in[11];
    p.gla_norm_w = (const float*)d_in[12]; p.gla_w_out = (const float*)d_in[13]; p.out = (float*)d_out; p.ws = (unsigned char*)d_ws;
    if (hipMemsetAsync((char*)d_ws + WS_BAR, 0, WS_BAR_BYTES, stream) != hipSuccess) { fprintf(stderr, "kernel_launch: memset of barrier words failed\n"); return; }
    void* args[] = {&p};
    hipError_t e = hipLaunchCooperativeKernel((const void*)fwd_megakernel, dim3(grid_blocks), dim3(512), args, LDS_BYTES, stream);
    if (e != hipSuccess) fprintf(stderr, "cooperative launch failed: %s (grid %d)\n", hipGetErrorString(e), grid_blocks);
}
```

Baseline: 3.527 ms.

## Use write-through sc1 stores and drop release fence in XCD barrier

Inter-phase global stores now go through sc1 (write-through) stores and agent-scope relaxed atomic stores. This lets the XCD barrier drop its release fence and vmcnt wait, so barriers no longer pay for a cache writeback. The initial barrier is also reordered to a single grid.sync after the prologue. Experimental knobs (rev order, pm0, light, GLA prefetch, unused tr_frag helpers) are removed, which also turns off the GLA prefetch path. Correctness now depends on every cross-block store being write-through, and the extra s_nop after each store adds a small cost.

```diff
diff --git a/kernel.hip b/kernel.hip
--- a/kernel.hip
+++ b/kernel.hip
@@ -21,14 +21,13 @@
 struct Gemm { const bf16_t* A; const bf16_t* Bt; int M, N, K; };
 
 struct StaticOrder {
-    int nM, nN, nwg, G, c, rev = 0, pm0 = 0;
+    int nM, nN, nwg, G, c;
     __host__ __device__ void init(int M, int N, int G_, int c_) { nM = M / BM; nN = N / BM; nwg = nM * nN; G = G_; c = c_; }
     __host__ __device__ bool next(int i, Unit& u) const {
         const long L = (long)i * G + c; if (L >= nwg) return false;
-        int wgid = rev ? nwg - 1 - (int)L : (int)L;
-        { const int q = nwg / NXCD, r = nwg % NXCD, xcd = wgid % NXCD, off = wgid / NXCD; wgid = (xcd < r ? xcd * (q + 1) : r * (q + 1) + (xcd - r) * q) + off; }
+        int wgid = (int)L; { const int q = nwg / NXCD, r = nwg % NXCD, xcd = wgid % NXCD, off = wgid / NXCD; wgid = (xcd < r ? xcd * (q + 1) : r * (q + 1) + (xcd - r) * q) + off; }
         const int nig = WGM * nN, gid = wgid / nig, fm = gid * WGM, gsz = (nM - fm) < WGM ? (nM - fm) : WGM;
-        u.pm = fm + ((wgid % nig) % gsz); u.pn = (wgid % nig) / gsz; if (pm0) u.pm &= 7; return true;
+        u.pm = fm + ((wgid % nig) % gsz); u.pn = (wgid % nig) / gsz; return true;
     }
     __device__ __forceinline__ void a_ready(const Unit&) const {}
     __device__ __forceinline__ void done(const Unit&) const {}
@@ -37,6 +36,11 @@
 __device__ __forceinline__ unsigned cvt_pk_bf16(float lo, float hi) { unsigned r; asm volatile("v_cvt_pk_bf16_f32 %0, %1, %2" : "=v"(r) : "v"(lo), "v"(hi)); return r; }
 __device__ __forceinline__ float silu_f(float x) { return x * __builtin_amdgcn_rcpf(1.0f + __builtin_amdgcn_exp2f(-1.44269504089f * x)); }
 __device__ __forceinline__ u32x4 pack8(const f32x4 a, const f32x4 b) { u32x4 w; w.x = cvt_pk_bf16(a[0], a[1]); w.y = cvt_pk_bf16(a[2], a[3]); w.z = cvt_pk_bf16(b[0], b[1]); w.w = cvt_pk_bf16(b[2], b[3]); return w; }
+__device__ __forceinline__ void wt16(void* p, u32x4 v) { asm volatile("global_store_dwordx4 %0, %1, off sc1\n\ts_nop 1" :: "v"(p), "v"(v)); }
+__device__ __forceinline__ void wt16(void* p, f32x4 v) { asm volatile("global_store_dwordx4 %0, %1, off sc1\n\ts_nop 1" :: "v"(p), "v"(v)); }
+__device__ __forceinline__ void wt8(void* p, unsigned long long v) { __hip_atomic_store((unsigned long long*)p, v, __ATOMIC_RELAXED, __HIP_MEMORY_SCOPE_AGENT); }
+__device__ __forceinline__ void wt8(void* p, u32x2 v) { wt8(p, (unsigned long long)v.x | ((unsigned long long)v.y << 32)); }
+__device__ __forceinline__ void wt4(float* p, float v) { __hip_atomic_store(p, v, __ATOMIC_RELAXED, __HIP_MEMORY_SCOPE_AGENT); }
 
 constexpr int MROWS_REAL = 32768;
 
@@ -53,14 +57,14 @@
                 f32x4 a0, a1;
 #pragma unroll
                 for (int j = 0; j < 4; ++j) { a0[j] = silu_f(acc[ai][0][m][0][j]) * acc[ai][1][m][0][j]; a1[j] = silu_f(acc[ai][0][m][1][j]) * acc[ai][1][m][1][j]; }
-                *(u32x4*)rowp = pack8(a0, a1);
+                wt16(rowp, pack8(a0, a1));
             }
     }
 };
 
 struct EpiResid {
     static constexpr bool PERM = false, AFTER_DRAIN = false;
-    const float* Rreal; const float* Rmeta; float* Oreal; float* Ometa; const float* stats; const float* gain; const float* bias; float alpha, scale; int light = 0;
+    const float* Rreal; const float* Rmeta; float* Oreal; float* Ometa; const float* stats; const float* gain; const float* bias; float alpha, scale;
     __device__ __forceinline__ void operator()(const f32x4 (&acc)[2][2][4][2], const Unit& u, int wr, int wc, int fr, int fq) const {
         const float* src = Rreal + (size_t)u.pm * BM * 1024;
         float* dst = Oreal + (size_t)u.pm * BM * 1024;
@@ -85,9 +89,9 @@
 #pragma unroll
                     for (int m = 0; m < 4; ++m) {
                         const size_t off = (size_t)(r0 + ai * HALF + m * 16) * 1024 + c;
-                        const f32x4 x = light ? (f32x4){0.f, 0.f, 0.f, 0.f} : *(const f32x4*)(src + off);
+                        const f32x4 x = *(const f32x4*)(src + off);
                         const f32x4 h = (x - mean[ai][m]) * rstd[ai][m] * gv + bv;
-                        *(f32x4*)(dst + off) = h * alpha + acc[ai][bj][m][n] * scale;
+                        wt16(dst + off, h * alpha + acc[ai][bj][m][n] * scale);
                     }
                 asm volatile("" ::: "memory");
             }
@@ -106,7 +110,7 @@
 #pragma unroll
                 for (int m = 0; m < 4; ++m) {
                     bf16_t* rowp = CU + (size_t)(row0 + ai * HALF + m * 16) * 1024 + col0;
-                    *(u32x4*)rowp = pack8(acc[ai][0][m][0] * acc[ai][1][m][0], acc[ai][0][m][1] * acc[ai][1][m][1]);
+                    wt16(rowp, pack8(acc[ai][0][m][0] * acc[ai][1][m][0], acc[ai][0][m][1] * acc[ai][1][m][1]));
                 }
         } else {
             const int col0 = (u.pn - 8) * BM + wc * 32 + 8 * fq;
@@ -116,7 +120,7 @@
                 for (int m = 0; m < 4; ++m) {
                     bf16_t* rowp = BG + (size_t)(row0 + ai * HALF + m * 16) * 1024 + col0;
 #pragma unroll
-                    for (int bj = 0; bj < 2; ++bj) *(u32x4*)(rowp + bj * HALF) = pack8(acc[ai][bj][m][0], acc[ai][bj][m][1]);
+                    for (int bj = 0; bj < 2; ++bj) wt16(rowp + bj * HALF, pack8(acc[ai][bj][m][0], acc[ai][bj][m][1]));
                 }
         }
     }
@@ -145,7 +149,7 @@
 #pragma unroll
                         for (int j = 0; j < 4; ++j) { v0[j] = silu_f(v0[j]); v1[j] = silu_f(v1[j]); }
                     }
-                    *(u32x4*)(rowp + bj * HALF) = pack8(v0, v1);
+                    wt16(rowp + bj * HALF, pack8(v0, v1));
                 }
             }
     }
@@ -344,7 +348,7 @@
 #pragma unroll
     for (int jj = 0; jj < 4; ++jj) { const int n = (lane >> 3) + 8 * jj; const LAS float* s = scr + (8 * c) * 33 + n;
         u32x4 o; o.x = pk2(s[0 * 33], s[1 * 33]); o.y = pk2(s[2 * 33], s[3 * 33]); o.z = pk2(s[4 * 33], s[5 * 33]); o.w = pk2(s[6 * 33], s[7 * 33]);
-        *(u32x4*)(WT + (size_t)(n0d + n) * K + k0 + 8 * c) = o; }
+        pg8::wt16(WT + (size_t)(n0d + n) * K + k0 + 8 * c, o); }
     LDS_WAIT(); asm volatile("" ::: "memory");
 }
 __device__ __forceinline__ void p0_matrix(const float* W, int K, int Nsrc, int Ndst, int mode, bf16* WT, LAS float* scr, int lane, int item) {
@@ -383,8 +387,8 @@
                 unsigned long long* o8 = (unsigned long long*)(HB + (size_t)m * D) + lane;
 #pragma unroll
                 for (int j = 0; j < 4; ++j) {
-                    o8[64 * j] = (unsigned long long)pk2(v[r][j][0], v[r][j][1]) | ((unsigned long long)pk2(v[r][j][2], v[r][j][3]) << 32);
-                    if (m >= MREAL) ((f32x4*)(METAR + (size_t)(m - MREAL) * D))[lane + 64 * j] = v[r][j];
+                    pg8::wt8(o8 + 64 * j, (unsigned long long)pk2(v[r][j][0], v[r][j][1]) | ((unsigned long long)pk2(v[r][j][2], v[r][j][3]) << 32));
+                    if (m >= MREAL) pg8::wt16((f32x4*)(METAR + (size_t)(m - MREAL) * D) + lane + 64 * j, v[r][j]);
                 } } }
     }
 }
@@ -419,10 +423,10 @@
 #pragma unroll
                     for (int j = 0; j < 4; ++j) ((f32x4*)(out + (size_t)m * D))[lane + 64 * j] = (v[r][j] - mean) * rstd * g[j] + bb[j];
                 } else {
-                    if (lane == 0) { stats[(size_t)m * 2] = mean; stats[(size_t)m * 2 + 1] = rstd; }
+                    if (lane == 0) { pg8::wt4(stats + (size_t)m * 2, mean); pg8::wt4(stats + (size_t)m * 2 + 1, rstd); }
                     unsigned long long* o8 = (unsigned long long*)(HB + (size_t)m * D) + lane;
 #pragma unroll
-                    for (int j = 0; j < 4; ++j) { const f32x4 y = (v[r][j] - mean) * rstd * g[j] + bb[j]; o8[64 * j] = (unsigned long long)pk2(y[0], y[1]) | ((unsigned long long)pk2(y[2], y[3]) << 32); }
+                    for (int j = 0; j < 4; ++j) { const f32x4 y = (v[r][j] - mean) * rstd * g[j] + bb[j]; pg8::wt8(o8 + 64 * j, (unsigned long long)pk2(y[0], y[1]) | ((unsigned long long)pk2(y[2], y[3]) << 32)); }
                 }
             }
         }
@@ -463,7 +467,7 @@
                         const float lo = bf_lo(b4[r][j][q]) * (wt[0][e] * bf_lo(x2[r][j][q]) + wt[1][e] * bf_lo(x1[r][j][q]) + wt[2][e] * bf_lo(x0[r][j][q]));
                         const float hi = bf_hi(b4[r][j][q]) * (wt[0][e + 1] * bf_hi(x2[r][j][q]) + wt[1][e + 1] * bf_hi(x1[r][j][q]) + wt[2][e + 1] * bf_hi(x0[r][j][q]));
                         o[q] = pk2(lo, hi); }
-                    *(u32x4*)(VO + (size_t)m * D + 8 * (lane + 64 * j)) = o; } } }
+                    pg8::wt16(VO + (size_t)m * D + 8 * (lane + 64 * j), o); } } }
     }
 }
 
@@ -474,25 +478,6 @@
 __device__ __forceinline__ s16x4 tr_read(unsigned a) { s16x4 r; asm volatile("ds_read_b64_tr_b16 %0, %1\n\ts_waitcnt lgkmcnt(0)" : "=&v"(r) : "v"(a) : "memory"); return r; }
 __device__ __forceinline__ bf16x8 tr_frag(unsigned a0, unsigned a1) { const s16x4 lo = tr_read(a0), hi = tr_read(a1); return __builtin_shufflevector(lo, hi, 0, 1, 2, 3, 4, 5, 6, 7); }
 __device__ __forceinline__ unsigned lds_u32(const LAS void* p) { return (unsigned)(uintptr_t)p; }
-__device__ __forceinline__ void tr_frag_x2(unsigned a0, unsigned a1, bf16x8 (&f)[2]) {
-    s16x4 l0, l1, h0, h1;
-    asm volatile("ds_read_b64_tr_b16 %0, %4\n\tds_read_b64_tr_b16 %1, %4 offset:32\n\tds_read_b64_tr_b16 %2, %5\n\tds_read_b64_tr_b16 %3, %5 offset:32\n\ts_waitcnt lgkmcnt(0)"
-                 : "=&v"(l0), "=&v"(l1), "=&v"(h0), "=&v"(h1) : "v"(a0), "v"(a1) : "memory");
-    f[0] = __builtin_shufflevector(l0, h0, 0, 1, 2, 3, 4, 5, 6, 7); f[1] = __builtin_shufflevector(l1, h1, 0, 1, 2, 3, 4, 5, 6, 7);
-}
-__device__ __forceinline__ void tr_frag_x8(unsigned a0, unsigned a1, bf16x8 (&f)[8]) {
-    s16x4 l0, l1, l2, l3, l4, l5, l6, l7, h0, h1, h2, h3, h4, h5, h6, h7;
-    asm volatile("ds_read_b64_tr_b16 %0, %16\n\tds_read_b64_tr_b16 %1, %16 offset:32\n\tds_read_b64_tr_b16 %2, %16 offset:64\n\tds_read_b64_tr_b16 %3, %16 offset:96\n\t"
-                 "ds_read_b64_tr_b16 %4, %16 offset:128\n\tds_read_b64_tr_b16 %5, %16 offset:160\n\tds_read_b64_tr_b16 %6, %16 offset:192\n\tds_read_b64_tr_b16 %7, %16 offset:224\n\t"
-                 "ds_read_b64_tr_b16 %8, %17\n\tds_read_b64_tr_b16 %9, %17 offset:32\n\tds_read_b64_tr_b16 %10, %17 offset:64\n\tds_read_b64_tr_b16 %11, %17 offset:96\n\t"
-                 "ds_read_b64_tr_b16 %12, %17 offset:128\n\tds_read_b64_tr_b16 %13, %17 offset:160\n\tds_read_b64_tr_b16 %14, %17 offset:192\n\tds_read_b64_tr_b16 %15, %17 offset:224\n\ts_waitcnt lgkmcnt(0)"
-                 : "=&v"(l0), "=&v"(l1), "=&v"(l2), "=&v"(l3), "=&v"(l4), "=&v"(l5), "=&v"(l6), "=&v"(l7), "=&v"(h0), "=&v"(h1), "=&v"(h2), "=&v"(h3), "=&v"(h4), "=&v"(h5), "=&v"(h6), "=&v"(h7)
-                 : "v"(a0), "v"(a1) : "memory");
-    f[0] = __builtin_shufflevector(l0, h0, 0, 1, 2, 3, 4, 5, 6, 7); f[1] = __builtin_shufflevector(l1, h1, 0, 1, 2, 3, 4, 5, 6, 7);
-    f[2] = __builtin_shufflevector(l2, h2, 0, 1, 2, 3, 4, 5, 6, 7); f[3] = __builtin_shufflevector(l3, h3, 0, 1, 2, 3, 4, 5, 6, 7);
-    f[4] = __builtin_shufflevector(l4, h4, 0, 1, 2, 3, 4, 5, 6, 7); f[5] = __builtin_shufflevector(l5, h5, 0, 1, 2, 3, 4, 5, 6, 7);
-    f[6] = __builtin_shufflevector(l6, h6, 0, 1, 2, 3, 4, 5, 6, 7); f[7] = __builtin_shufflevector(l7, h7, 0, 1, 2, 3, 4, 5, 6, 7);
-}
 
 constexpr int GLA_UNITS = (NCH - 1) * 16 + 4;
 __device__ __forceinline__ void gla_unit(int idx, int& n, int& b, int& h) { if (idx < (NCH - 1) * 16) { n = 1 + (idx >> 4); b = (idx & 15) >> 2; h = idx & 3; } else { n = 0; b = 0; h = idx - (NCH - 1) * 16; } }
@@ -534,21 +519,20 @@
     LAS float* sB = (LAS float*)(lds + GL_B); LAS bf16* sK = (LAS bf16*)(lds + GL_K); LAS bf16* sV = (LAS bf16*)(lds + GL_V);
     const int fr = lane & 15, fq = lane >> 4;
     const u32x4 z4 = (u32x4){0u, 0u, 0u, 0u};
-    const int kd8 = (tid & 15) * 8, cb = tid >> 4;
-    f32x4 gzv; float w[16]; float bia; u32x4 kv[2], vv[4];
-#define G1_LOAD(IDX) do { int n_, b_, h_; gla_unit((IDX), n_, b_, h_); gzv = (f32x4){0.f, 0.f, 0.f, 0.f}; \
-        if (tid < 256) { const int row = gla_row(b_, n_, tid >> 2); if (row >= 0) gzv = *(const f32x4*)(GZ + (size_t)row * 16 + (tid & 3) * 4); } \
-        _Pragma("unroll") for (int r = 0; r < 16; ++r) w[r] = p.gla_w_up[r * 512 + h_ * 128 + (tid & 127)]; \
-        bia = p.gla_b_gate[h_ * 128 + (tid & 127)]; \
-        _Pragma("unroll") for (int i = 0; i < 2; ++i) { const int row = gla_row(b_, n_, cb + 32 * i); kv[i] = (row >= 0) ? *(const u32x4*)(Kb + (size_t)row * 512 + h_ * 128 + kd8) : z4; } \
-        _Pragma("unroll") for (int i = 0; i < 4; ++i) { const int ii = tid + 512 * i, row = gla_row(b_, n_, ii >> 5); vv[i] = (row >= 0) ? *(const u32x4*)(Vb + (size_t)row * D + h_ * 256 + (ii & 31) * 8) : z4; } } while (0)
-#ifndef G1_PREFETCH
-#define G1_PREFETCH 1
-#endif
-    if (G1_PREFETCH && (int)blockIdx.x < GLA_UNITS) G1_LOAD(blockIdx.x);
     for (int idx = blockIdx.x; idx < GLA_UNITS; idx += gridDim.x) {
         int n, b, h; gla_unit(idx, n, b, h); const int unit = n * 16 + b * 4 + h;
-        if (!G1_PREFETCH) G1_LOAD(idx);
+        f32x4 gzv = (f32x4){0.f, 0.f, 0.f, 0.f};
+        if (tid < 256) { const int row = gla_row(b, n, tid >> 2); if (row >= 0) gzv = *(const f32x4*)(GZ + (size_t)row * 16 + (tid & 3) * 4); }
+        float w[16];
+#pragma unroll
+        for (int r = 0; r < 16; ++r) w[r] = p.gla_w_up[r * 512 + h * 128 + (tid & 127)];
+        const float bia = p.gla_b_gate[h * 128 + (tid & 127)];
+        const int kd8 = (tid & 15) * 8, cb = tid >> 4;
+        u32x4 kv[2], vv[4];
+#pragma unroll
+        for (int i = 0; i < 2; ++i) { const int row = gla_row(b, n, cb + 32 * i); kv[i] = (row >= 0) ? *(const u32x4*)(Kb + (size_t)row * 512 + h * 128 + kd8) : z4; }
+#pragma unroll
+        for (int i = 0; i < 4; ++i) { const int ii = tid + 512 * i, row = gla_row(b, n, ii >> 5); vv[i] = (row >= 0) ? *(const u32x4*)(Vb + (size_t)row * D + h * 256 + (ii & 31) * 8) : z4; }
         gla_cumdecay(lds, gzv, w, bia, n, tid);
         {
             float bl[8];
@@ -560,11 +544,10 @@
 #pragma unroll
                 for (int j = 0; j < 8; ++j) kf[j] *= __expf(bl[j] - sB[c * BSTR + kd8 + j]);
                 *(LAS u32x4*)(sK + c * KSTR + kd8) = pack8f(kf); }
-            if (tid < 128) Dec[(size_t)unit * 128 + tid] = __expf(sB[63 * BSTR + tid]);
+            if (tid < 128) pg8::wt4(Dec + (size_t)unit * 128 + tid, __expf(sB[63 * BSTR + tid]));
 #pragma unroll
             for (int i = 0; i < 4; ++i) { const int ii = tid + 512 * i; *(LAS u32x4*)(sV + (ii >> 5) * VSTR + (ii & 31) * 8) = vv[i]; }
         }
-        if (G1_PREFETCH) { const int nx = idx + (int)gridDim.x; if (nx < GLA_UNITS) G1_LOAD(nx); }
         __syncthreads();
         f32x4 acc[8][2];
 #pragma unroll
@@ -588,7 +571,7 @@
 #pragma unroll
             for (int j = 0; j < 2; ++j) { const int vd = 32 * wave + 16 * j + fr, kd = 16 * i + 4 * fq;
                 u32x2 wv; wv.x = pk2(acc[i][j][0], acc[i][j][1]); wv.y = pk2(acc[i][j][2], acc[i][j][3]);
-                *(u32x2*)(Uu + vd * 128 + kd) = wv; }
+                pg8::wt8(Uu + vd * 128 + kd, wv); }
         __syncthreads();
     }
 }
@@ -607,7 +590,7 @@
                 uu[i] = *(const u32x2*)(Ub + unit * 32768 + e4); dd[i] = *(const f32x4*)(Dec + unit * 128 + kd); }
 #pragma unroll
             for (int i = 0; i < 8; ++i) { const size_t unit = (size_t)(n0 + i) * 16 + bh;
-                u32x2 wv; wv.x = pk2(S0, S1); wv.y = pk2(S2, S3); *(u32x2*)(Ub + unit * 32768 + e4) = wv;
+                u32x2 wv; wv.x = pk2(S0, S1); wv.y = pk2(S2, S3); pg8::wt8(Ub + unit * 32768 + e4, wv);
                 S0 = dd[i][0] * S0 + bf_lo(uu[i].x); S1 = dd[i][1] * S1 + bf_hi(uu[i].x); S2 = dd[i][2] * S2 + bf_lo(uu[i].y); S3 = dd[i][3] * S3 + bf_hi(uu[i].y); }
         }
     }
@@ -733,7 +716,7 @@
                     const float o0 = acc[mi][xi][0] * rinv * nw[xi][0] * bf_lo(gg[mi][xi].x), o1 = acc[mi][xi][1] * rinv * nw[xi][1] * bf_hi(gg[mi][xi].x);
                     const float o2 = acc[mi][xi][2] * rinv * nw[xi][2] * bf_lo(gg[mi][xi].y), o3 = acc[mi][xi][3] * rinv * nw[xi][3] * bf_hi(gg[mi][xi].y);
                     u32x2 wv; wv.x = pk2(o0, o1); wv.y = pk2(o2, o3);
-                    *(u32x2*)(Ob + (size_t)row * D + h * 256 + vd) = wv; }
+                    pg8::wt8(Ob + (size_t)row * D + h * 256 + vd, wv); }
             }
         }
         __syncthreads();
@@ -786,7 +769,6 @@
     if (threadIdx.x == 0) {
         unsigned* bar = b.bar;
         __builtin_amdgcn_s_waitcnt(0);
-        __builtin_amdgcn_fence(__ATOMIC_RELEASE, "agent"); asm volatile("s_waitcnt vmcnt(0)" ::: "memory");
         unsigned nloc = b.st[0], nx = b.st[1];
         if (nloc == 0u) { xcd_barrier_complete(bar, b.x, nloc, nx); b.st[0] = nloc; b.st[1] = nx; }
         const unsigned old = xb_add(&bar[XB_XSUB(b.x)], 1u);
@@ -836,7 +818,7 @@
     if (wave == 0) { f32x4 a;
 #pragma unroll
         for (int j = 0; j < 4; ++j) a[j] = pg8::silu_f(g[j]) * u[j];
-        *(u32x2*)(ACT + (size_t)(MMETA0 + (lane & 15)) * FF + 16 * t + 4 * (lane >> 4)) = pack4(a); }
+        pg8::wt8(ACT + (size_t)(MMETA0 + (lane & 15)) * FF + 16 * t + 4 * (lane >> 4), pack4(a)); }
 }
 __device__ __forceinline__ void mini_resid(LAS unsigned char* lds, const bf16* A, int K, const bf16* Wt, const float* src, float* dst, const float* stats, const float* gain, const float* bias, float scale, int t, int wave, int lane) {
     f32x4 r[2];
@@ -848,16 +830,16 @@
             const f32x4 x = *(const f32x4*)(src + (size_t)row * D + col);
             f32x4 h = x;
             if (stats) h = (x - mean) * rstd * *(const f32x4*)(gain + col) + *(const f32x4*)(bias + col);
-            *(f32x4*)(dst + (size_t)row * D + col) = h * ALPHA + r[q] * scale; } }
+            pg8::wt16(dst + (size_t)row * D + col, h * ALPHA + r[q] * scale); } }
 }
 __device__ __forceinline__ void mini_conv_in(LAS unsigned char* lds, const bf16* HB, const bf16* Wt, bf16* CU, bf16* BG, int t, int wave, int lane) {
     f32x4 a, b;
     if (t < 64) { const int pn = t >> 3, j0 = (t & 7) * 16;
         mini_gemm(lds, HB + (size_t)MMETA0 * D, Wt + (size_t)(256 * pn + j0) * D, Wt + (size_t)(256 * pn + 128 + j0) * D, D, wave, lane, a, b);
-        if (wave == 0) *(u32x2*)(CU + (size_t)(MMETA0 + (lane & 15)) * D + 16 * t + 4 * (lane >> 4)) = pack4(a * b);
+        if (wave == 0) pg8::wt8(CU + (size_t)(MMETA0 + (lane & 15)) * D + 16 * t + 4 * (lane >> 4), pack4(a * b));
     } else { const int c0 = 16 * (t - 64);
         mini_gemm(lds, HB + (size_t)MMETA0 * D, Wt + (size_t)(2048 + c0) * D, Wt + (size_t)(2048 + c0) * D, D, wave, lane, a, b);
-        if (wave == 0) *(u32x2*)(BG + (size_t)(MMETA0 + (lane & 15)) * D + c0 + 4 * (lane >> 4)) = pack4(a); }
+        if (wave == 0) pg8::wt8(BG + (size_t)(MMETA0 + (lane & 15)) * D + c0 + 4 * (lane >> 4), pack4(a)); }
 }
 __device__ __forceinline__ void mini_gla_in(LAS unsigned char* lds, const bf16* HB, const bf16* Wt, bf16* Q, bf16* Kk, bf16* V, bf16* G, float qscale, int t, int wave, int lane) {
     f32x4 r[2];
@@ -865,13 +847,13 @@
     if (wave == 0) { const size_t row = MMETA0 + (lane & 15);
 #pragma unroll
         for (int q = 0; q < 2; ++q) { const int c = 32 * t + 16 * q + 4 * (lane >> 4); f32x4 v = r[q];
-            if (c < 512) *(u32x2*)(Q + row * 512 + c) = pack4(v * qscale);
-            else if (c < 1024) *(u32x2*)(Kk + row * 512 + (c - 512)) = pack4(v);
-            else if (c < 2048) *(u32x2*)(V + row * D + (c - 1024)) = pack4(v);
+            if (c < 512) pg8::wt8(Q + row * 512 + c, pack4(v * qscale));
+            else if (c < 1024) pg8::wt8(Kk + row * 512 + (c - 512), pack4(v));
+            else if (c < 2048) pg8::wt8(V + row * D + (c - 1024), pack4(v));
             else {
 #pragma unroll
                 for (int j = 0; j < 4; ++j) v[j] = pg8::silu_f(v[j]);
-                *(u32x2*)(G + row * D + (c - 2048)) = pack4(v); } } }
+                pg8::wt8(G + row * D + (c - 2048), pack4(v)); } } }
 }
 __device__ __forceinline__ void gz_phase(const bf16* HB, const bf16* Wgz, float* GZ, int gw, int NGW, int lane) {
     const int fr = lane & 15, fq = lane >> 4;
@@ -884,22 +866,13 @@
             a0 = __builtin_amdgcn_mfma_f32_16x16x32_bf16(*(const bf16x8*)(bp + 32 * ks), *(const bf16x8*)(ap + 32 * ks), a0, 0, 0, 0);
             a1 = __builtin_amdgcn_mfma_f32_16x16x32_bf16(*(const bf16x8*)(bp + 32 * ks + 32), *(const bf16x8*)(ap + 32 * ks + 32), a1, 0, 0, 0);
         }
-        *(f32x4*)(GZ + (row0 + fr) * 16 + 4 * fq) = a0 + a1;
+        pg8::wt16(GZ + (row0 + fr) * 16 + 4 * fq, a0 + a1);
     }
 }
 
 
 #ifndef REP_G1
 #define REP_G1 1
-#endif
-#ifndef REV_G2
-#define REV_G2 0
-#endif
-#ifndef REP_PM0
-#define REP_PM0 0
-#endif
-#ifndef REP_LIGHT
-#define REP_LIGHT 0
 #endif
 #ifndef REP_G2
 #define REP_G2 0
@@ -917,8 +890,8 @@
 #define REP_MIX 1
 #endif
 template <class Epi>
-__device__ __forceinline__ void run_gemm(LAS unsigned char* lds, const bf16* A, const bf16* Bt, int N, int K, const Epi& E, int rev = 0, int pm0 = 0) {
-    pg8::Gemm g{A, Bt, MREAL, N, K}; pg8::StaticOrder S; S.init(MREAL, N, (int)gridDim.x, (int)blockIdx.x); S.rev = rev; S.pm0 = pm0;
+__device__ __forceinline__ void run_gemm(LAS unsigned char* lds, const bf16* A, const bf16* Bt, int N, int K, const Epi& E) {
+    pg8::Gemm g{A, Bt, MREAL, N, K}; pg8::StaticOrder S; S.init(MREAL, N, (int)gridDim.x, (int)blockIdx.x);
     pg8::gemm_phase<Epi, pg8::StaticOrder, true, true>(lds, g, S, E);
 }
 
@@ -930,7 +903,6 @@
     __syncthreads();
     const XcdBarrier xbar = xcd_barrier_post((unsigned*)(p.ws + WS_BAR), (volatile LAS unsigned*)(lds + LDS_BYTES - 64));
 #define GSYNC() xcd_barrier(xbar)
-    grid.sync();
     const int tid0 = threadIdx.x;
 #define FRESH_IDS() int tid = tid0; asm volatile("" : "+v"(tid)); const int lane = tid & 63, wave = __builtin_amdgcn_readfirstlane(tid >> 6); const int gw = vcu * 8 + wave
     const int G = gridDim.x, bx = blockIdx.x;
@@ -943,7 +915,7 @@
 #ifndef NO_P0
     { FRESH_IDS(); p0_prologue(p, lds, gw, NGW, wave, lane); }
 #endif
-    GSYNC();
+    grid.sync();
 
     int lnk = 0;
 #pragma clang loop unroll(disable)
@@ -957,8 +929,8 @@
             if (lnk == 0) E2 = pg8::EpiResid{p.x, METAR, p.out, XM, nullptr, nullptr, nullptr, ALPHA, 0.5f};
             else E2 = pg8::EpiResid{p.out, XM, p.out, XM, STATS, p.ln_gain + (lnk - 1) * D, p.ln_bias + (lnk - 1) * D, ALPHA, 0.5f};
             { FRESH_IDS(); if (bx >= 64 && bx < 96) mini_resid(lds, ACT, FF, (const bf16*)(ws + WS_WFO + (size_t)blk * SZ_WFO), lnk == 0 ? METAR : XM, XM, E2.stats, E2.gain, E2.bias, 0.5f, bx - 64, wave, lane); }
-            for (int rep = 0; rep < REP_G2; ++rep) { pg8::EpiResid E3 = E2; E3.Oreal = (float*)(big + BIG_U); E3.light = REP_LIGHT; run_gemm(lds, ACT, (const bf16*)(ws + WS_WFO + (size_t)blk * SZ_WFO), D, FF, E3, 0, REP_PM0); }
-            run_gemm(lds, ACT, (const bf16*)(ws + WS_WFO + (size_t)blk * SZ_WFO), D, FF, E2, REV_G2);
+            for (int rep = 0; rep < REP_G2; ++rep) { pg8::EpiResid E3 = E2; E3.Oreal = (float*)(big + BIG_U); run_gemm(lds, ACT, (const bf16*)(ws + WS_WFO + (size_t)blk * SZ_WFO), D, FF, E3); }
+            run_gemm(lds, ACT, (const bf16*)(ws + WS_WFO + (size_t)blk * SZ_WFO), D, FF, E2);
             GSYNC();
             if (blk == 3) { FRESH_IDS(); ln_phase<true>(p.out, XM, p.ln_gain + 5 * D, p.ln_bias + 5 * D, nullptr, nullptr, p.out, gw, NGW, lane); break; }
             for (int rep = 0; rep < REP_LN; ++rep) { FRESH_IDS(); ln_phase<false>(p.out, XM, p.ln_gain + lnk * D, p.ln_bias + lnk * D, HB, STATS, nullptr, gw, NGW, lane); } ++lnk;
```

Result: faster. 3.458 ms (-2.0%).
